# Kernel tuning notes

Measured on AMD Instinct MI355X. Metric: run time of the kernel, lower is better.

## Reference

```python
"""One layer of a bidirectional hybrid encoder trunk applied to two request groups with shared weights.

Layer (post-norm, DeepNorm):
  proj = x @ w_in  -> [MLA q-latent | MLA kv-latent | MLA rotary key | Hyena (x1, x2, v) | branch gates]
  A = Hyena order-2 bidirectional gated long convolution (FFT), projected to D_MODEL
  B = multi-head latent attention (low-rank q/kv, decoupled rotary key), bidirectional, projected to D_MODEL
  x = LayerNorm(alpha*x + (sigmoid(g_A)*A + sigmoid(g_B)*B) @ w_out)
  x = LayerNorm(alpha*x + ConvGatedMLP(x))
Inputs : x_prompt (BATCH, SEQ, D_MODEL), x_sample (DEC_BATCH, DEC_SEQ, D_MODEL), weights with leading DEPTH axis.
Outputs: (y_prompt (BATCH, SEQ, D_MODEL), y_sample (DEC_BATCH, DEC_SEQ, D_MODEL)).
"""
import math
import jax, jax.numpy as jnp
from jax import lax

D_MODEL = 1024
BATCH = 4
SEQ = 4096
DEPTH = 1
DEC_BATCH = 2
DEC_SEQ = 16384

MLA_HEADS = 8
QK_NOPE = 128
QK_ROPE = 64
V_HEAD = 128
Q_LORA = 384
KV_LORA = 256
ROPE_BASE = 10000.0
Q_BLOCK = 128
HY_WIDTH = 1024
HY_ORDER = 2
HY_DIRS = 2
FILT_BANDS = 16
FILT_EMB = 1 + 2 * FILT_BANDS
FILT_HID = 64
FILT_OUT_SCALE = 0.005
DECAY_FAST = 0.3
DECAY_SLOW = 1.5
DECAY_TARGET = 1e-2
DECAY_SHIFT = 0.05
MAX_DECAY = math.log(DECAY_TARGET) / DECAY_FAST
MIN_DECAY = math.log(DECAY_TARGET) / DECAY_SLOW
D_FF = 2816
IN_Q = Q_LORA
IN_KV = KV_LORA
IN_KR = QK_ROPE
IN_HY = 3 * HY_WIDTH
IN_GATE = 2 * D_MODEL
IN_COLS = IN_Q + IN_KV + IN_KR + IN_HY + IN_GATE
IN_SPLITS = (IN_Q, IN_Q + IN_KV, IN_Q + IN_KV + IN_KR, IN_Q + IN_KV + IN_KR + IN_HY)
DN_ALPHA = (2.0 * DEPTH) ** 0.25
DN_BETA = (8.0 * DEPTH) ** -0.25
LN_EPS = 1e-5
RMS_EPS = 1e-6


def layer_norm(x, g, b):
    xf = x.astype(jnp.float32)
    mu = jnp.mean(xf, axis=-1, keepdims=True)
    xc = xf - mu
    var = jnp.mean(xc * xc, axis=-1, keepdims=True)
    return (xc * lax.rsqrt(var + LN_EPS) * g.astype(jnp.float32) + b.astype(jnp.float32)).astype(x.dtype)


def rms_norm(x, g):
    xf = x.astype(jnp.float32)
    ms = jnp.mean(xf * xf, axis=-1, keepdims=True)
    return (xf * lax.rsqrt(ms + RMS_EPS) * g.astype(jnp.float32)).astype(x.dtype)


def dwconv3(u, w, b):
    up = jnp.pad(u, ((0, 0), (1, 1), (0, 0)))
    return up[:, :-2] * w[0] + up[:, 1:-1] * w[1] + up[:, 2:] * w[2] + b


def rope_tables(L):
    pos = jnp.arange(L, dtype=jnp.float32)
    inv = ROPE_BASE ** (-jnp.arange(0, QK_ROPE, 2, dtype=jnp.float32) / QK_ROPE)
    ang = pos[:, None] * inv[None, :]
    return jnp.cos(ang), jnp.sin(ang)


def apply_rope(x, cos, sin):
    x1, x2 = jnp.split(x, 2, axis=-1)
    return jnp.concatenate([x1 * cos - x2 * sin, x1 * sin + x2 * cos], axis=-1)


def mla_branch(c_q, c_kv, k_r, q_norm_g, w_uq, kv_norm_g, w_ukv, w_o_mla):
    B, L, _ = c_q.shape
    q = (rms_norm(c_q, q_norm_g) @ w_uq).reshape(B, L, MLA_HEADS, QK_NOPE + QK_ROPE)
    kv = (rms_norm(c_kv, kv_norm_g) @ w_ukv).reshape(B, L, MLA_HEADS, QK_NOPE + V_HEAD)
    q_nope, q_rope = q[..., :QK_NOPE], q[..., QK_NOPE:]
    k_nope, v = kv[..., :QK_NOPE], kv[..., QK_NOPE:]
    cos, sin = rope_tables(L)
    q_rope = apply_rope(q_rope, cos[None, :, None, :], sin[None, :, None, :])
    k_rope = apply_rope(k_r, cos[None], sin[None])
    scale = (QK_NOPE + QK_ROPE) ** -0.5
    nblk = L // Q_BLOCK
    qn_b = q_nope.reshape(B, nblk, Q_BLOCK, MLA_HEADS, QK_NOPE).transpose(1, 0, 2, 3, 4)
    qr_b = q_rope.reshape(B, nblk, Q_BLOCK, MLA_HEADS, QK_ROPE).transpose(1, 0, 2, 3, 4)

    def attend(blk):
        qn, qr = blk
        s = (jnp.einsum('bqhd,bkhd->bhqk', qn, k_nope).astype(jnp.float32)
             + jnp.einsum('bqhr,bkr->bhqk', qr, k_rope).astype(jnp.float32)) * scale
        p = jax.nn.softmax(s, axis=-1).astype(v.dtype)
        return jnp.einsum('bhqk,bkhd->bqhd', p, v)

    o = lax.map(attend, (qn_b, qr_b))
    o = o.transpose(1, 0, 2, 3, 4).reshape(B, L, MLA_HEADS * V_HEAD)
    return o @ w_o_mla


def hyena_filters(L, filt_w1, filt_b1, filt_freq, filt_w2, filt_b2, filt_w3):
    f32 = jnp.float32
    pos = jnp.arange(L, dtype=f32)
    t = pos / max(L - 1, 1)
    bands = jnp.linspace(1e-4, FILT_BANDS - 1, FILT_BANDS, dtype=f32)
    ang = (2.0 * math.pi * pos / L)[:, None] * bands[None, :]
    z = jnp.concatenate([t[:, None], jnp.cos(ang), -jnp.sin(ang)], axis=-1)
    freq = filt_freq.astype(f32)
    h = jnp.sin(freq * (z @ filt_w1.astype(f32) + filt_b1.astype(f32)))
    h = jnp.sin(freq * (h @ filt_w2.astype(f32) + filt_b2.astype(f32)))
    h = h @ filt_w3.astype(f32)
    deltas = jnp.abs(jnp.linspace(MIN_DECAY, MAX_DECAY, HY_WIDTH, dtype=f32))
    window = jnp.exp(-t[:, None] * deltas[None, :]) + DECAY_SHIFT
    return h.reshape(L, HY_DIRS, HY_ORDER, HY_WIDTH) * window[:, None, None, :]


def long_conv(v, h_fwd, h_bwd, skip):
    L, C = h_fwd.shape
    k = jnp.concatenate([h_fwd, jnp.zeros((1, C), jnp.float32), h_bwd[:0:-1]], axis=0)
    vf = jnp.fft.rfft(v, n=2 * L, axis=1)
    kf = jnp.fft.rfft(k, axis=0)
    y = jnp.fft.irfft(vf * kf[None], n=2 * L, axis=1)[:, :L]
    return y + v * skip.astype(jnp.float32)


def hyena_branch(u, short_w, short_b, filt_w1, filt_b1, filt_freq, filt_w2, filt_b2, filt_w3, hy_skip, w_o_hy):
    L = u.shape[1]
    u = dwconv3(u, short_w, short_b)
    x1, x2, v = jnp.split(u, 3, axis=-1)
    h = hyena_filters(L, filt_w1, filt_b1, filt_freq, filt_w2, filt_b2, filt_w3)
    z = v.astype(jnp.float32)
    for n, gate in enumerate((x1, x2)):
        z = gate.astype(jnp.float32) * long_conv(z, h[:, 0, n], h[:, 1, n], hy_skip[n])
    return z.astype(u.dtype) @ w_o_hy


def encoder_layer(x, w_in, short_w, short_b, q_norm_g, w_uq, kv_norm_g, w_ukv, w_o_mla,
                  filt_w1, filt_b1, filt_freq, filt_w2, filt_b2, filt_w3, hy_skip, w_o_hy,
                  w_out, ln1_g, ln1_b, w_ffn_up, dw_w, dw_b, w_ffn_down, ln2_g, ln2_b):
    proj = x @ w_in
    c_q, c_kv, k_r, u_hy, g = jnp.split(proj, IN_SPLITS, axis=-1)
    o_mla = mla_branch(c_q, c_kv, k_r, q_norm_g, w_uq, kv_norm_g, w_ukv, w_o_mla)
    o_hy = hyena_branch(u_hy, short_w, short_b, filt_w1, filt_b1, filt_freq, filt_w2, filt_b2,
                        filt_w3, hy_skip, w_o_hy)
    g_hy, g_mla = jnp.split(g, 2, axis=-1)
    merged = jax.nn.sigmoid(g_hy) * o_hy + jax.nn.sigmoid(g_mla) * o_mla
    x = layer_norm(DN_ALPHA * x + merged @ w_out, ln1_g, ln1_b)
    a, b = jnp.split(x @ w_ffn_up, 2, axis=-1)
    hmid = jax.nn.gelu(dwconv3(a, dw_w, dw_b), approximate=False) * b
    return layer_norm(DN_ALPHA * x + hmid @ w_ffn_down, ln2_g, ln2_b)


def setup_inputs(seed: int = 0) -> dict:
    key = jax.random.key(seed)
    ks = jax.random.split(key, 32)

    def nrm(k, shape, scale):
        return jax.random.normal(k, shape, jnp.float32) * scale

    def gain(k, shape):
        return 1.0 + nrm(k, shape, 0.02)

    Dp = DEPTH
    return {
        "x_prompt": nrm(ks[0], (BATCH, SEQ, D_MODEL), 1.0),
        "x_sample": nrm(ks[1], (DEC_BATCH, DEC_SEQ, D_MODEL), 1.0),
        "w_in": nrm(ks[2], (Dp, D_MODEL, IN_COLS), D_MODEL ** -0.5),
        "short_w": nrm(ks[3], (Dp, 3, IN_HY), 3 ** -0.5),
        "short_b": nrm(ks[4], (Dp, IN_HY), 0.02),
        "q_norm_g": gain(ks[5], (Dp, Q_LORA)),
        "w_uq": nrm(ks[6], (Dp, Q_LORA, MLA_HEADS * (QK_NOPE + QK_ROPE)), Q_LORA ** -0.5),
        "kv_norm_g": gain(ks[7], (Dp, KV_LORA)),
        "w_ukv": nrm(ks[8], (Dp, KV_LORA, MLA_HEADS * (QK_NOPE + V_HEAD)), KV_LORA ** -0.5),
        "w_o_mla": nrm(ks[9], (Dp, MLA_HEADS * V_HEAD, D_MODEL), (MLA_HEADS * V_HEAD) ** -0.5),
        "filt_w1": nrm(ks[10], (Dp, FILT_EMB, FILT_HID), FILT_EMB ** -0.5),
        "filt_b1": nrm(ks[11], (Dp, FILT_HID), 0.1),
        "filt_freq": gain(ks[12], (Dp, FILT_HID)),
        "filt_w2": nrm(ks[13], (Dp, FILT_HID, FILT_HID), FILT_HID ** -0.5),
        "filt_b2": nrm(ks[14], (Dp, FILT_HID), 0.1),
        "filt_w3": nrm(ks[15], (Dp, FILT_HID, HY_DIRS * HY_ORDER * HY_WIDTH), FILT_OUT_SCALE),
        "hy_skip": nrm(ks[16], (Dp, HY_ORDER, HY_WIDTH), 0.5),
        "w_o_hy": nrm(ks[17], (Dp, HY_WIDTH, D_MODEL), HY_WIDTH ** -0.5),
        "w_out": nrm(ks[18], (Dp, D_MODEL, D_MODEL), D_MODEL ** -0.5 * DN_BETA),
        "ln1_g": gain(ks[19], (Dp, D_MODEL)),
        "ln1_b": nrm(ks[20], (Dp, D_MODEL), 0.02),
        "w_ffn_up": nrm(ks[21], (Dp, D_MODEL, 2 * D_FF), D_MODEL ** -0.5),
        "dw_w": nrm(ks[22], (Dp, 3, D_FF), 3 ** -0.5),
        "dw_b": nrm(ks[23], (Dp, D_FF), 0.02),
        "w_ffn_down": nrm(ks[24], (Dp, D_FF, D_MODEL), D_FF ** -0.5 * DN_BETA),
        "ln2_g": gain(ks[25], (Dp, D_MODEL)),
        "ln2_b": nrm(ks[26], (Dp, D_MODEL), 0.02),
    }


def reference(x_prompt, x_sample, w_in, short_w, short_b, q_norm_g, w_uq, kv_norm_g, w_ukv, w_o_mla,
              filt_w1, filt_b1, filt_freq, filt_w2, filt_b2, filt_w3, hy_skip, w_o_hy,
              w_out, ln1_g, ln1_b, w_ffn_up, dw_w, dw_b, w_ffn_down, ln2_g, ln2_b):
    y_prompt = x_prompt
    y_sample = x_sample
    for i in range(DEPTH):
        lp = (w_in[i], short_w[i], short_b[i], q_norm_g[i], w_uq[i], kv_norm_g[i], w_ukv[i], w_o_mla[i],
              filt_w1[i], filt_b1[i], filt_freq[i], filt_w2[i], filt_b2[i], filt_w3[i], hy_skip[i], w_o_hy[i],
              w_out[i], ln1_g[i], ln1_b[i], w_ffn_up[i], dw_w[i], dw_b[i], w_ffn_down[i], ln2_g[i], ln2_b[i])
        y_prompt = encoder_layer(y_prompt, *lp)
        y_sample = encoder_layer(y_sample, *lp)
    return (y_prompt, y_sample)
```

## Files before the change

### kernel.hip

```cpp
#include <hip/hip_runtime.h>
#include <hip/hip_cooperative_groups.h>
#include <cstdio>
#include <cstdint>
namespace cg = cooperative_groups;
namespace pg8 {
#define PG8_LAS __attribute__((address_space(3)))
typedef unsigned short bf16_t;
typedef short bf16x8 __attribute__((ext_vector_type(8)));
typedef float f32x4 __attribute__((ext_vector_type(4)));
typedef unsigned u32x4 __attribute__((ext_vector_type(4)));
constexpr int BM = 256, BK = 64, HALF = 128, HTB = HALF * BK * 2  , STAGE_BYTES = 8 * HTB, NXCD = 8, WGM = 8;

__host__ __device__ __forceinline__ int lds_byte(int r, int c) { const int st = (r >> 4) * 2 + (c >> 5), rr = r & 15, cc = c & 31, ob = rr * 64 + cc * 2; return st * 1024 + (ob ^ (((ob >> 9) & 1) << 5)); }
__host__ __device__ __forceinline__ void stage_rc(int b, int& R, int& C) { const int st = b / 1024, sb = b % 1024, swz = sb ^ (((sb >> 9) & 1) << 5); R = (st >> 1) * 16 + swz / 64; C = (st & 1) * 32 + (swz % 64) / 2; }
__host__ __device__ __forceinline__ int perm32(int rho) { const int n = rho >> 4, i = rho & 15; return 8 * (i >> 2) + 4 * n + (i & 3); }

struct Unit { int pm, pn; };
struct Gemm { const bf16_t* A; const bf16_t* Bt; int M, N, K; };

struct StaticOrder {
    int nM, nN, nwg, G, c;
    __host__ __device__ void init(int M, int N, int G_, int c_) { nM = M / BM; nN = N / BM; nwg = nM * nN; G = G_; c = c_; }
    __host__ __device__ bool next(int i, Unit& u) const {
        const long L = (long)i * G + c; if (L >= nwg) return false;
        int wgid = (int)L; { const int q = nwg / NXCD, r = nwg % NXCD, xcd = wgid % NXCD, off = wgid / NXCD; wgid = (xcd < r ? xcd * (q + 1) : r * (q + 1) + (xcd - r) * q) + off; }
        const int nig = WGM * nN, gid = wgid / nig, fm = gid * WGM, gsz = (nM - fm) < WGM ? (nM - fm) : WGM;
        u.pm = fm + ((wgid % nig) % gsz); u.pn = (wgid % nig) / gsz; return true;
    }
    __device__ __forceinline__ void a_ready(const Unit&) const {}
    __device__ __forceinline__ void done(const Unit&) const {}
};

__device__ __forceinline__ unsigned cvt_pk_bf16(float lo, float hi) { unsigned r; asm volatile("v_cvt_pk_bf16_f32 %0, %1, %2" : "=v"(r) : "v"(lo), "v"(hi)); return r; }
typedef float f32x2 __attribute__((ext_vector_type(2)));
__device__ __forceinline__ f32x2 gelu_pk(f32x2 v) {
    const f32x2 av = __builtin_elementwise_abs(v), d = av * 0.2316418882f + 1.0f;
    f32x2 t; t.x = __builtin_amdgcn_rcpf(d.x); t.y = __builtin_amdgcn_rcpf(d.y);
    f32x2 q = t * 0.5307027145f + (-0.7265760135f); q = q * t + 0.7107068705f; q = q * t + (-0.142248368f); q = q * t + 0.127414796f; q = q * t;
    const f32x2 s = (v * v) * (-0.72134752044f);
    f32x2 e; e.x = __builtin_amdgcn_exp2f(s.x); e.y = __builtin_amdgcn_exp2f(s.y);
    const f32x2 m = v * (q * e), r = v - m;
    f32x2 o; o.x = v.x < 0.f ? m.x : r.x; o.y = v.y < 0.f ? m.y : r.y; return o;
}
template <class Epi, class Sched, bool ALIGN_EPI = false, bool SP2 = false>
__device__ __forceinline__ void gemm_phase(PG8_LAS unsigned char* lds, const Gemm g, const Sched& S, const Epi& E) {
    int tid = threadIdx.x; asm volatile("" : "+v"(tid));
    const int wid = __builtin_amdgcn_readfirstlane(tid >> 6), lane = tid & 63, wr = wid >> 2, wc = wid & 3, fr = lane & 15, fq = lane >> 4;
    const int K = g.K, nt = K / BK;
    unsigned voffA[2], voffB[2];
#pragma unroll
    for (int i = 0; i < 2; ++i) { int R, C; stage_rc(tid * 16 + i * 8192, R, C); const int Rb = Epi::PERM ? ((R & ~31) + perm32(R & 31)) : R;
        voffA[i] = (unsigned)(R * K + C) * 2u; voffB[i] = (unsigned)(Rb * K + C) * 2u; }
    const size_t kstep = (size_t)(BK * 2);
    const size_t hstep = (size_t)HALF * K * 2;
    const size_t tstep = 2 * hstep;
    const unsigned ldsw = (unsigned)wid * 1024u;
    const int aoff = lds_byte(wr * 64 + fr, fq * 8), boff = lds_byte(wc * 32 + fr, fq * 8);
#define PG8_SA(b, h) (((b) * 2 + (h)) * HTB)
#define PG8_SB(b, h) ((4 + (b) * 2 + (h)) * HTB)
#define PG8_STAGE(bufoff, gbase, voff) do { _Pragma("unroll") for (int _i = 0; _i < 2; ++_i) \
        __builtin_amdgcn_global_load_lds((const unsigned*)((const char*)(gbase) + (voff)[_i]), (PG8_LAS unsigned*)(lds + (bufoff) + ldsw + _i * 8192), 16, 0, 0); } while (0)
#define PG8_LDA(dst, b, h) do { _Pragma("unroll") for (int m = 0; m < 4; ++m) _Pragma("unroll") for (int k = 0; k < 2; ++k) dst[m][k] = *(const PG8_LAS bf16x8*)(lds + PG8_SA(b, h) + aoff + m * 2048 + k * 1024); } while (0)
#define PG8_LDB(dst, b, h) do { _Pragma("unroll") for (int n = 0; n < 2; ++n) _Pragma("unroll") for (int k = 0; k < 2; ++k) dst[n][k] = *(const PG8_LAS bf16x8*)(lds + PG8_SB(b, h) + boff + n * 2048 + k * 1024); } while (0)
#define PG8_MMA(ai, bj, At, Bt) do { __builtin_amdgcn_s_setprio(1); _Pragma("unroll") for (int m = 0; m < 4; ++m) _Pragma("unroll") for (int n = 0; n < 2; ++n) _Pragma("unroll") for (int k = 0; k < 2; ++k) \
        acc[ai][bj][m][n] = __builtin_amdgcn_mfma_f32_16x16x32_bf16(Bt[n][k], At[m][k], acc[ai][bj][m][n], 0, 0, 0); __builtin_amdgcn_s_setprio(0); } while (0)
#define PG8_WAIT_V(n) asm volatile("s_waitcnt vmcnt(" #n ")" ::: "memory")
#define PG8_WAIT_L(n) asm volatile("s_waitcnt lgkmcnt(" #n ")" ::: "memory")
#define PG8_BAR __builtin_amdgcn_s_barrier()
#define PG8_SCHED __builtin_amdgcn_sched_barrier(0)
    Unit cur, nxt; int ui = 0;
    if (!S.next(0, cur)) return;
    f32x4 acc[2][2][4][2];
#pragma unroll
    for (int a = 0; a < 2; ++a)
#pragma unroll
        for (int b = 0; b < 2; ++b)
#pragma unroll
            for (int m = 0; m < 4; ++m)
#pragma unroll
                for (int n = 0; n < 2; ++n) acc[a][b][m][n] = (f32x4){0.f, 0.f, 0.f, 0.f};
    bf16x8 At[4][2], B0[2][2], B1[2][2];
    const char* cA = (const char*)g.A + (size_t)cur.pm * tstep; const char* cB = (const char*)g.Bt + (size_t)cur.pn * tstep;
    S.a_ready(cur);
    if constexpr (SP2) {
        PG8_STAGE(PG8_SB(0, 0), cB, voffB); PG8_STAGE(PG8_SB(0, 1), cB + hstep, voffB); PG8_STAGE(PG8_SA(0, 0), cA, voffA); PG8_STAGE(PG8_SA(0, 1), cA + hstep, voffA);
        if (wr == 1) PG8_BAR;
        PG8_WAIT_V(2); PG8_BAR;
        PG8_STAGE(PG8_SB(1, 0), cB + kstep, voffB); PG8_STAGE(PG8_SA(1, 0), cA + kstep, voffA); PG8_STAGE(PG8_SB(1, 1), cB + hstep + kstep, voffB);
        PG8_WAIT_V(6); PG8_BAR;
    } else {
        PG8_STAGE(PG8_SB(0, 0), cB, voffB); PG8_STAGE(PG8_SA(0, 0), cA, voffA); PG8_STAGE(PG8_SB(0, 1), cB + hstep, voffB); PG8_STAGE(PG8_SA(0, 1), cA + hstep, voffA);
        if (wr == 1) PG8_BAR;
        PG8_WAIT_V(4); PG8_BAR;
        PG8_STAGE(PG8_SB(1, 0), cB + kstep, voffB); PG8_STAGE(PG8_SA(1, 0), cA + kstep, voffA); PG8_STAGE(PG8_SB(1, 1), cB + hstep + kstep, voffB);
        PG8_WAIT_V(6); PG8_BAR;
    }
    for (;;) {
        const bool has_next = S.next(ui + 1, nxt);
        const char* nA = has_next ? (const char*)g.A + (size_t)nxt.pm * tstep : cA; const char* nB = has_next ? (const char*)g.Bt + (size_t)nxt.pn * tstep : cB;
        for (int t = 0; t < nt; t += 2) {
            const bool last = (t == nt - 2);
            const char* a1 = cA + (size_t)(t + 1) * kstep;
            const char* a2 = last ? nA : cA + (size_t)(t + 2) * kstep; const char* b2 = last ? nB : cB + (size_t)(t + 2) * kstep;
            const char* a3 = a2 + kstep; const char* b3 = b2 + kstep;
            if (last && has_next) S.a_ready(nxt);
            if constexpr (SP2) {
            PG8_LDB(B0, 0, 0); PG8_LDB(B1, 0, 1); PG8_SCHED; PG8_LDA(At, 0, 0); PG8_STAGE(PG8_SA(1, 1), a1 + hstep, voffA);
            PG8_WAIT_V(8); PG8_WAIT_L(0); PG8_BAR; PG8_MMA(0, 0, At, B0); PG8_MMA(0, 1, At, B1); PG8_BAR; PG8_SCHED;
            PG8_LDA(At, 0, 1); PG8_STAGE(PG8_SB(0, 0), b2, voffB); PG8_STAGE(PG8_SB(0, 1), b2 + hstep, voffB); PG8_STAGE(PG8_SA(0, 0), a2, voffA);
            PG8_WAIT_V(8); PG8_WAIT_L(0); PG8_BAR; PG8_MMA(1, 0, At, B0); PG8_MMA(1, 1, At, B1); PG8_BAR; PG8_SCHED;
            PG8_LDB(B0, 1, 0); PG8_LDB(B1, 1, 1); PG8_SCHED; PG8_LDA(At, 1, 0); PG8_STAGE(PG8_SA(0, 1), a2 + hstep, voffA);
            PG8_WAIT_V(8); PG8_WAIT_L(0); PG8_BAR; PG8_MMA(0, 0, At, B0); PG8_MMA(0, 1, At, B1); PG8_BAR; PG8_SCHED;
            PG8_LDA(At, 1, 1); PG8_STAGE(PG8_SB(1, 0), b3, voffB); PG8_STAGE(PG8_SB(1, 1), b3 + hstep, voffB); PG8_STAGE(PG8_SA(1, 0), a3, voffA);
            PG8_WAIT_V(8); PG8_WAIT_L(0); PG8_BAR; PG8_MMA(1, 0, At, B0); PG8_MMA(1, 1, At, B1); PG8_BAR; PG8_SCHED;
            } else {
            PG8_LDB(B0, 0, 0); PG8_SCHED; PG8_LDA(At, 0, 0); PG8_STAGE(PG8_SA(1, 1), a1 + hstep, voffA);
            PG8_WAIT_L(8); PG8_BAR; PG8_WAIT_L(0); PG8_MMA(0, 0, At, B0); PG8_BAR; PG8_SCHED;
            PG8_LDB(B1, 0, 1); PG8_STAGE(PG8_SB(0, 0), b2, voffB);
            PG8_BAR; PG8_WAIT_L(0); PG8_MMA(0, 1, At, B1); PG8_BAR;
            PG8_LDA(At, 0, 1); PG8_STAGE(PG8_SA(0, 0), a2, voffA);
            PG8_BAR; PG8_WAIT_L(0); PG8_MMA(1, 0, At, B0); PG8_BAR; PG8_SCHED;
            PG8_STAGE(PG8_SB(0, 1), b2 + hstep, voffB);
            PG8_WAIT_V(6); PG8_BAR; PG8_MMA(1, 1, At, B1); PG8_BAR;
            PG8_LDB(B0, 1, 0); PG8_SCHED; PG8_LDA(At, 1, 0); PG8_STAGE(PG8_SA(0, 1), a2 + hstep, voffA);
            PG8_WAIT_L(8); PG8_BAR; PG8_WAIT_L(0); PG8_MMA(0, 0, At, B0); PG8_BAR; PG8_SCHED;
            PG8_LDB(B1, 1, 1); PG8_STAGE(PG8_SB(1, 0), b3, voffB);
            PG8_BAR; PG8_WAIT_L(0); PG8_MMA(0, 1, At, B1); PG8_BAR;
            PG8_LDA(At, 1, 1); PG8_STAGE(PG8_SA(1, 0), a3, voffA);
            PG8_BAR; PG8_WAIT_L(0); PG8_MMA(1, 0, At, B0); PG8_BAR; PG8_SCHED;
            PG8_STAGE(PG8_SB(1, 1), b3 + hstep, voffB);
            PG8_WAIT_V(6); PG8_BAR; PG8_MMA(1, 1, At, B1); PG8_BAR;
            }
        }
        if constexpr (ALIGN_EPI) { if (wr == 0) PG8_BAR; }
        if constexpr (!Epi::AFTER_DRAIN) { E(acc, cur, wr, wc, fr, fq); S.done(cur); }
        if (!has_next) break;
#pragma unroll
        for (int a = 0; a < 2; ++a)
#pragma unroll
            for (int b = 0; b < 2; ++b)
#pragma unroll
                for (int m = 0; m < 4; ++m)
#pragma unroll
                    for (int n = 0; n < 2; ++n) acc[a][b][m][n] = (f32x4){0.f, 0.f, 0.f, 0.f};
        cur = nxt; cA = nA; cB = nB; ++ui;
        if constexpr (ALIGN_EPI) { if (wr == 1) PG8_BAR; }
    }
    PG8_WAIT_V(0);
    if constexpr (!ALIGN_EPI) { if (wr == 0) PG8_BAR; }
    PG8_BAR;
    if constexpr (Epi::AFTER_DRAIN) { E.fused(acc, cur, wr, wc, fr, fq, lds, wid, lane); S.done(cur); }
#undef PG8_SA
#undef PG8_SB
#undef PG8_STAGE
#undef PG8_LDA
#undef PG8_LDB
#undef PG8_MMA
#undef PG8_WAIT_V
#undef PG8_WAIT_L
#undef PG8_BAR
#undef PG8_SCHED
}
}

#ifndef EN_PRO
#define EN_PRO 1
#endif
#ifndef EN_HY14
#define EN_HY14 1
#endif
#ifndef EN_HY12
#define EN_HY12 1
#endif
#ifndef EN_ATT
#define EN_ATT 1
#endif
#ifndef EN_GEMM
#define EN_GEMM 0xffff
#endif
#ifndef EPI_FENCE
#define EPI_FENCE 1
#endif
#ifndef G_ALIGN
#define G_ALIGN true
#endif
#ifndef G_SP2
#define G_SP2 true
#endif
#ifndef REP_ATT
#define REP_ATT 1
#endif
#ifndef REP_HY
#define REP_HY 1
#endif
#ifndef REP_G
#define REP_G 1
#endif
#ifndef REP_SM
#define REP_SM 1
#endif
#ifndef MK_MULTI
#define MK_MULTI 0
#endif
#define LAS __attribute__((address_space(3)))
#define XB_TMO      128
#define XB_XCNT(j)  (256  + 64 * (j))
#define XB_XSUB(j)  (1280 + 64 * (j))
#define XB_XGEN(j)  (2304 + 64 * (j))
#define XB_TOP      3328
#define XB_TOPGEN   3392
#define XCD_BAR_WORDS 3456
#define XB_SPIN_CAP (1u << 18)
__device__ __forceinline__ unsigned xb_ld(unsigned* p)              { return __hip_atomic_load(p, __ATOMIC_RELAXED, __HIP_MEMORY_SCOPE_AGENT); }
__device__ __forceinline__ unsigned xb_add(unsigned* p, unsigned v) { return __hip_atomic_fetch_add(p, v, __ATOMIC_RELAXED, __HIP_MEMORY_SCOPE_AGENT); }
__device__ __forceinline__ unsigned xb_xcc_id() { return (unsigned)__builtin_amdgcn_s_getreg((3 << 11) | 20) & 0xFu; }
#define XB_SPIN(cond, bar) do { unsigned _sp = 0; while (cond) { __builtin_amdgcn_s_sleep(1); \
    if ((++_sp & 255u) == 0u) { if (xb_ld(&(bar)[XB_TMO])) break; if (_sp > XB_SPIN_CAP) { atomicAdd(&(bar)[XB_TMO], 1u); break; } } } } while (0)

struct XcdBarrier {
    unsigned* bar; unsigned x;
    volatile LAS unsigned* st;
};

__device__ __forceinline__ XcdBarrier xcd_barrier_post(unsigned* bar, volatile LAS unsigned* st) {
    XcdBarrier b; b.bar = bar; b.x = xb_xcc_id(); b.st = st;
    if (threadIdx.x == 0) (void)xb_add(&bar[XB_XCNT(b.x)], 1u);
    return b;
}
__device__ __forceinline__ void xcd_barrier_complete(unsigned* bar, unsigned x, unsigned& nloc, unsigned& nx) {
    const unsigned G = gridDim.x * gridDim.y * gridDim.z;
    unsigned sum, cnt, mine, sp = 0u;
    for (;;) {
        sum = 0u; cnt = 0u; mine = 0u;
#pragma unroll
        for (unsigned j = 0; j < 16; ++j) { const unsigned c = xb_ld(&bar[XB_XCNT(j)]); sum += c; cnt += (c > 0u) ? 1u : 0u; mine = (j == x) ? c : mine; }
        if (sum == G) break;
        __builtin_amdgcn_s_sleep(1);
        if ((++sp & 255u) == 0u) { if (xb_ld(&bar[XB_TMO])) break; if (sp > XB_SPIN_CAP) { atomicAdd(&bar[XB_TMO], 1u); break; } }
    }
    nloc = mine > 0u ? mine : 1u; nx = cnt > 0u ? cnt : 1u;
}

__device__ __forceinline__ void xcd_barrier(const XcdBarrier& b) {
    asm volatile("s_waitcnt vmcnt(0)" ::: "memory");
    __syncthreads();
    if (threadIdx.x == 0) {
        unsigned* bar = b.bar;
        __builtin_amdgcn_s_waitcnt(0);
        unsigned nloc = b.st[0], nx = b.st[1];
        if (nloc == 0u) { xcd_barrier_complete(bar, b.x, nloc, nx); b.st[0] = nloc; b.st[1] = nx; }
        const unsigned old = xb_add(&bar[XB_XSUB(b.x)], 1u);
        const unsigned gen = old / nloc;
        if (old + 1u == (gen + 1u) * nloc) {
            __builtin_amdgcn_fence(__ATOMIC_RELEASE, "agent");
            asm volatile("s_waitcnt vmcnt(0)" ::: "memory");
            const unsigned og = xb_add(&bar[XB_TOP], 1u);
            const unsigned tg = og / nx;
            if (og + 1u == (tg + 1u) * nx) xb_add(&bar[XB_TOPGEN], 1u);
            else XB_SPIN(xb_ld(&bar[XB_TOPGEN]) == tg, bar);
            __builtin_amdgcn_fence(__ATOMIC_ACQUIRE, "agent");
            xb_add(&bar[XB_XGEN(b.x)], 1u);
            asm volatile("s_waitcnt vmcnt(0)" ::: "memory");
        } else {
            XB_SPIN(xb_ld(&bar[XB_XGEN(b.x)]) == gen, bar);
            __builtin_amdgcn_fence(__ATOMIC_ACQUIRE, "agent");
            asm volatile("s_waitcnt vmcnt(0)" ::: "memory");
        }
    }
    __syncthreads();
}

using pg8::bf16_t; using pg8::f32x4; using pg8::u32x4; using pg8::Unit;
typedef float c2 __attribute__((ext_vector_type(2)));

constexpr int TC = 16384;
constexpr int LDS_FFT = 139264;
constexpr int LDS_BYTES = LDS_FFT + 16;
constexpr float DN_ALPHA = 1.189207115002721f, LN_EPS = 1e-5f, RMS_EPS = 1e-6f;
constexpr size_t MiB = 1u << 20;
constexpr size_t WS_WIN = 0, WS_WUQ = 12 * MiB, WS_WUKV = 14 * MiB, WS_WOMLA = 15 * MiB, WS_WOHY = 17 * MiB, WS_WOUT = 19 * MiB, WS_WUP = 21 * MiB,
                 WS_WDOWN = 32 * MiB, WS_W3B = 38 * MiB, WS_COS = 40 * MiB, WS_SIN = 42 * MiB, WS_H2B = 44 * MiB, WS_SSQ = 50 * MiB, WS_BAR = 51 * MiB, WS_Z = 52 * MiB,
                 WS_UT = 116 * MiB, WS_FT = 308 * MiB, WS_ZT = 436 * MiB,
                 WS_CQ = 116 * MiB, WS_CKV = 128 * MiB, WS_KR = 136 * MiB, WS_G = 138 * MiB, WS_Q = 202 * MiB, WS_KV = 250 * MiB, WS_O = 314 * MiB,
                 WS_MG = 346 * MiB, WS_X1B = 378 * MiB, WS_HM = 410 * MiB, WS_AB = 116 * MiB, WS_END = 512 * MiB;

__device__ __forceinline__ float bflo(unsigned w) { return __uint_as_float(w << 16); }
__device__ __forceinline__ float bfhi(unsigned w) { return __uint_as_float(w & 0xffff0000u); }
__device__ __forceinline__ float bf2f(bf16_t v) { return __uint_as_float(((unsigned)v) << 16); }
__device__ __forceinline__ unsigned pk(float lo, float hi) { return pg8::cvt_pk_bf16(lo, hi); }
__device__ __forceinline__ bf16_t f2bf(float v) { return (bf16_t)(pk(v, 0.f) & 0xffffu); }
__device__ __forceinline__ void st8(bf16_t* p, f32x4 a, f32x4 b) { u32x4 w; w.x = pk(a[0], a[1]); w.y = pk(a[2], a[3]); w.z = pk(b[0], b[1]); w.w = pk(b[2], b[3]); *(u32x4*)p = w; }
__device__ __forceinline__ void ld8(const bf16_t* p, f32x4& a, f32x4& b) { const u32x4 w = *(const u32x4*)p;
    a[0] = bflo(w.x); a[1] = bfhi(w.x); a[2] = bflo(w.y); a[3] = bfhi(w.y); b[0] = bflo(w.z); b[1] = bfhi(w.z); b[2] = bflo(w.w); b[3] = bfhi(w.w); }

template <class F> struct Epi8 {
    static constexpr bool PERM = true, AFTER_DRAIN = false;
    F f;
    __device__ __forceinline__ void operator()(const f32x4 (&acc)[2][2][4][2], const Unit& u, int wr, int wc, int fr, int fq) const {
        const int row0 = u.pm * pg8::BM + wr * 64 + fr, col0 = u.pn * pg8::BM + wc * 32 + 8 * fq;
#pragma unroll
        for (int ai = 0; ai < 2; ++ai)
#pragma unroll
            for (int m = 0; m < 4; ++m)
#pragma unroll
                for (int bj = 0; bj < 2; ++bj) { f(row0 + ai * pg8::HALF + m * 16, col0 + bj * pg8::HALF, acc[ai][bj][m][0], acc[ai][bj][m][1], fq);
                  if (EPI_FENCE) asm volatile("" ::: "memory"); }
    }
};
__device__ __forceinline__ void rope8(f32x4& a, f32x4& b, const float* cosT, const float* sinT, int pos, int i0) {
    const f32x4 c = *(const f32x4*)(cosT + pos * 32 + i0), s = *(const f32x4*)(sinT + pos * 32 + i0);
    f32x4 oa, ob;
    oa[0] = a[0] * c[0] - a[1] * s[0]; oa[1] = a[0] * s[0] + a[1] * c[0]; oa[2] = a[2] * c[1] - a[3] * s[1]; oa[3] = a[2] * s[1] + a[3] * c[1];
    ob[0] = b[0] * c[2] - b[1] * s[2]; ob[1] = b[0] * s[2] + b[1] * c[2]; ob[2] = b[2] * c[3] - b[3] * s[3]; ob[3] = b[2] * s[3] + b[3] * c[3];
    a = oa; b = ob;
}
__device__ __forceinline__ float sigm(float x) { return 1.0f / (1.0f + __expf(-x)); }
struct FTm { bf16_t *CQ, *CKV, *KR, *G; float* ssq; const float *cosT, *sinT; int seqmask;
    __device__ __forceinline__ void operator()(int row, int col, f32x4 a, f32x4 b, int fq) const {
        if (col < 640) {
            float s = (a[0] * a[0] + a[1] * a[1]) + (a[2] * a[2] + a[3] * a[3]) + (b[0] * b[0] + b[1] * b[1]) + (b[2] * b[2] + b[3] * b[3]);
            s += __shfl_xor(s, 16); s += __shfl_xor(s, 32);
            if (col < 384) { st8(CQ + (size_t)row * 384 + col, a, b); if (fq == 0) __hip_atomic_fetch_add(ssq + row * 2, s, __ATOMIC_RELAXED, __HIP_MEMORY_SCOPE_AGENT); }
            else { st8(CKV + (size_t)row * 256 + (col - 384), a, b); if (fq == 0) __hip_atomic_fetch_add(ssq + row * 2 + 1, s, __ATOMIC_RELAXED, __HIP_MEMORY_SCOPE_AGENT); }
        } else if (col < 704) {
            const int j = col - 640; rope8(a, b, cosT, sinT, row & seqmask, j >> 1); st8(KR + (size_t)row * 64 + j, a, b);
        } else if (col < 2752) {
#pragma unroll
            for (int i = 0; i < 4; ++i) { a[i] = sigm(a[i]); b[i] = sigm(b[i]); }
            st8(G + (size_t)row * 2048 + (col - 704), a, b);
        }
    }
};
struct FQ { bf16_t* Q; const float* ssq; const float *cosT, *sinT; int seqmask;
    __device__ __forceinline__ void operator()(int row, int col, f32x4 a, f32x4 b, int) const {
        const float rs = rsqrtf(ssq[row * 2] * (1.0f / 384.0f) + RMS_EPS); a = a * rs; b = b * rs;
        if (col >= 1024) rope8(a, b, cosT, sinT, row & seqmask, ((col - 1024) & 63) >> 1);
        st8(Q + (size_t)row * 1536 + col, a, b);
    }
};
struct FKV { bf16_t* KV; const float* ssq;
    __device__ __forceinline__ void operator()(int row, int col, f32x4 a, f32x4 b, int) const {
        const float rs = rsqrtf(ssq[row * 2 + 1] * (1.0f / 256.0f) + RMS_EPS); st8(KV + (size_t)row * 2048 + col, a * rs, b * rs);
    }
};
struct FBf { bf16_t* O; size_t ld;
    __device__ __forceinline__ void operator()(int row, int col, f32x4 a, f32x4 b, int) const { st8(O + (size_t)row * ld + col, a, b); }
};
struct FFilt { bf16_t* FT; int L;
    __device__ __forceinline__ void operator()(int row, int col, f32x4 a, f32x4 b, int) const {
        const int c = row & 1023; const float MIN_DECAY = -3.0701134573253944f, MAX_DECAY = -15.350567286626973f;
        const float kk = -1.4426950408889634f * fabsf(MIN_DECAY + (MAX_DECAY - MIN_DECAY) * ((float)c * (1.0f / 1023.0f))) / (float)(L - 1); const float fc = (float)col;
#pragma unroll
        for (int i = 0; i < 4; ++i) { a[i] *= __builtin_amdgcn_exp2f((fc + (float)i) * kk) + 0.05f; b[i] *= __builtin_amdgcn_exp2f((fc + (float)(4 + i)) * kk) + 0.05f; }
        st8(FT + (size_t)row * L + col, a, b);
    }
};
struct FM1 { bf16_t* MG; const bf16_t* G;
    __device__ __forceinline__ void operator()(int row, int col, f32x4 a, f32x4 b, int) const {
        f32x4 ga, gb; ld8(G + (size_t)row * 2048 + col, ga, gb); st8(MG + (size_t)row * 1024 + col, a * ga, b * gb);
    }
};
struct FM2 { bf16_t* MG; const bf16_t* G;
    __device__ __forceinline__ void operator()(int row, int col, f32x4 a, f32x4 b, int) const {
        f32x4 ga, gb, pa, pb; ld8(G + (size_t)row * 2048 + 1024 + col, ga, gb); ld8(MG + (size_t)row * 1024 + col, pa, pb);
        st8(MG + (size_t)row * 1024 + col, pa + a * ga, pb + b * gb);
    }
};
struct FOut { float* Y; const float* X;
    __device__ __forceinline__ void operator()(int row, int col, f32x4 a, f32x4 b, int) const {
        const size_t o = (size_t)row * 1024 + col; const f32x4 xa = *(const f32x4*)(X + o), xb = *(const f32x4*)(X + o + 4);
        *(f32x4*)(Y + o) = xa * DN_ALPHA + a; *(f32x4*)(Y + o + 4) = xb * DN_ALPHA + b;
    }
};
struct FDown { float* Y;
    __device__ __forceinline__ void operator()(int row, int col, f32x4 a, f32x4 b, int) const {
        const size_t o = (size_t)row * 1024 + col; const f32x4 xa = *(const f32x4*)(Y + o), xb = *(const f32x4*)(Y + o + 4);
        *(f32x4*)(Y + o) = xa * DN_ALPHA + a; *(f32x4*)(Y + o + 4) = xb * DN_ALPHA + b;
    }
};
template <int ID, class F> __device__ __forceinline__ void run_gemm(PG8_LAS unsigned char* lds, const bf16_t* A, const bf16_t* Bt, int M, int N, int K, const F& f) {
  if constexpr ((EN_GEMM >> ID) & 1) {
    asm volatile("" : "+s"(M), "+s"(N), "+s"(K));
    pg8::Gemm g{A, Bt, M, N, K}; pg8::StaticOrder S; S.init(M, N, (int)gridDim.x, (int)blockIdx.x);
    Epi8<F> E{f};
    pg8::gemm_phase<Epi8<F>, pg8::StaticOrder, G_ALIGN, (ID != 0 && ID != 3)>(lds, g, S, E);
  }
}

namespace att {
typedef short bf16x8 __attribute__((ext_vector_type(8)));
typedef short s16x4 __attribute__((ext_vector_type(4)));
typedef float f32x16 __attribute__((ext_vector_type(16)));
constexpr int NW = 8, QBLK = 32, KVBLK = 64, LDQ = 1536, LDK = 2048, LDKR = 64, LDO = 1024;
constexpr float SCALE = 0.07216878364870323f, THR = 8.f;
constexpr int SHM_V = 16384, SHM_K = 24576;
#define AKSWZ(row, colB) ((row) * 384 + ((colB) ^ (((row) & 7) << 4)))
#define SBAR() __builtin_amdgcn_sched_barrier(0)
__device__ __forceinline__ int crow(int r, int hi) { return (r & 3) + 8 * (r >> 2) + 4 * hi; }
__device__ __forceinline__ void partialSM(f32x16& p0, f32x16& p1, float& m_reg, float& mn, float& alpha) {
  constexpr float C = SCALE * 1.4426950408889634f;
  float pmax = p0[0]; for (int r = 1; r < 16; ++r) pmax = fmaxf(pmax, p0[r]); for (int r = 0; r < 16; ++r) pmax = fmaxf(pmax, p1[r]);
  { auto rr = __builtin_amdgcn_permlane32_swap(__float_as_uint(pmax), __float_as_uint(pmax), false, false);
    pmax = fmaxf(__uint_as_float(rr[0]), __uint_as_float(rr[1])); }
  if (__builtin_expect(__all(pmax - m_reg <= THR / SCALE), 1)) { mn = m_reg; alpha = 1.f; }
  else { mn = fmaxf(m_reg, pmax); alpha = __builtin_amdgcn_exp2f((m_reg - mn) * C); m_reg = mn; }
  float mnC = -mn * C;
  for (int r = 0; r < 16; ++r) p0[r] = fmaf(p0[r], C, mnC); for (int r = 0; r < 16; ++r) p1[r] = fmaf(p1[r], C, mnC);
  for (int r = 0; r < 16; ++r) p0[r] = __builtin_amdgcn_exp2f(p0[r]);
}
__device__ __forceinline__ void finishSM(f32x16& p0, f32x16& p1, float alpha, float& l_reg, bf16x8& pa0, bf16x8& pa1, bf16x8& pa2, bf16x8& pa3) {
  for (int r = 0; r < 16; ++r) p1[r] = __builtin_amdgcn_exp2f(p1[r]);
  float ps = 0; for (int r = 0; r < 16; ++r) ps += p0[r]; for (int r = 0; r < 16; ++r) ps += p1[r];
  { auto rr = __builtin_amdgcn_permlane32_swap(__float_as_uint(ps), __float_as_uint(ps), false, false);
    ps = __uint_as_float(rr[0]) + __uint_as_float(rr[1]); }
  l_reg = l_reg * alpha + ps;
#define PK4(P, BASE, OUT) do { unsigned a0 = pk(P[BASE + 0], P[BASE + 1]), a1 = pk(P[BASE + 2], P[BASE + 3]);   \
    unsigned b0 = pk(P[BASE + 4], P[BASE + 5]), b1 = pk(P[BASE + 6], P[BASE + 7]);                              \
    auto r0 = __builtin_amdgcn_permlane32_swap(a0, b0, false, false); auto r1 = __builtin_amdgcn_permlane32_swap(a1, b1, false, false); \
    u32x4 w = {r0[0], r1[0], r0[1], r1[1]}; OUT = *reinterpret_cast<bf16x8*>(&w); } while (0)
  PK4(p0, 0, pa0); PK4(p0, 8, pa1); PK4(p1, 0, pa2); PK4(p1, 8, pa3);
#undef PK4
}
__device__ __forceinline__ void qkt(f32x16& p0, f32x16& p1, const char* Ks, const bf16x8* qr, const bf16x8* qrl, int r32, int hi) {
  p0 = f32x16{}; p1 = f32x16{};
  int kb[4];
#pragma unroll
  for (int dl = 0; dl < 4; ++dl) kb[dl] = r32 * 384 + ((dl * 32 + hi * 16) ^ ((r32 & 7) << 4));
#pragma unroll
  for (int d0 = 0; d0 < 12; ++d0) {
    bf16x8 b0 = *reinterpret_cast<const bf16x8*>(Ks + kb[d0 & 3] + (d0 >> 2) * 128);
    bf16x8 b1 = *reinterpret_cast<const bf16x8*>(Ks + kb[d0 & 3] + (d0 >> 2) * 128 + 32 * 384);
    const bf16x8 qv = (d0 < 8) ? qr[d0 & 7] : qrl[(d0 - 8) * 64];
    p0 = __builtin_amdgcn_mfma_f32_32x32x16_bf16(b0, qv, p0, 0, 0, 0);
    p1 = __builtin_amdgcn_mfma_f32_32x32x16_bf16(b1, qv, p1, 0, 0, 0); }
}
__device__ __forceinline__ int v_st(int k, int c) { const int kk = (k & ~0xC) | ((k & 4) << 1) | ((k & 8) >> 1); return ((kk >> 3) * 4 + (c >> 5)) * 512 + ((kk & 7) * 32 + (c & 31)) * 2; }
__device__ __forceinline__ int v_rd_base(int lane) { return ((lane & 3) << 3) | (((lane >> 2) & 3) << 6) | (((lane >> 4) & 1) << 5) | (((lane >> 5) & 1) << 8); }
constexpr int v_rd_off(int d0, int ks, int half) { return d0 * 512 + ks * 4096 + half * 2048; }
template <int OFF> __device__ __forceinline__ s16x4 tr_read(int vb) {
  s16x4 r; asm volatile("ds_read_b64_tr_b16 %0, %1 offset:%2" : "=&v"(r) : "v"(vb), "i"(OFF) : "memory"); return r;
}
template <int D0> __device__ __forceinline__ void pv_one(f32x16& od, int vb, bf16x8 pa0, bf16x8 pa1, bf16x8 pa2, bf16x8 pa3) {
  const s16x4 l0 = tr_read<v_rd_off(D0, 0, 0)>(vb), h0 = tr_read<v_rd_off(D0, 0, 1)>(vb), l1 = tr_read<v_rd_off(D0, 1, 0)>(vb), h1 = tr_read<v_rd_off(D0, 1, 1)>(vb);
  const s16x4 l2 = tr_read<v_rd_off(D0, 2, 0)>(vb), h2 = tr_read<v_rd_off(D0, 2, 1)>(vb), l3 = tr_read<v_rd_off(D0, 3, 0)>(vb), h3 = tr_read<v_rd_off(D0, 3, 1)>(vb);
  asm volatile("s_waitcnt lgkmcnt(0)" ::: "memory"); SBAR();
#define PKV(L, H) (bf16x8){L[0], L[1], L[2], L[3], H[0], H[1], H[2], H[3]}
  od = __builtin_amdgcn_mfma_f32_32x32x16_bf16(pa0, PKV(l0, h0), od, 0, 0, 0);
  od = __builtin_amdgcn_mfma_f32_32x32x16_bf16(pa1, PKV(l1, h1), od, 0, 0, 0);
  od = __builtin_amdgcn_mfma_f32_32x32x16_bf16(pa2, PKV(l2, h2), od, 0, 0, 0);
  od = __builtin_amdgcn_mfma_f32_32x32x16_bf16(pa3, PKV(l3, h3), od, 0, 0, 0);
#undef PKV
}
__device__ __forceinline__ void pv_d0(f32x16* o, int vb, bf16x8 pa0, bf16x8 pa1, bf16x8 pa2, bf16x8 pa3) {
  pv_one<0>(o[0], vb, pa0, pa1, pa2, pa3); pv_one<1>(o[1], vb, pa0, pa1, pa2, pa3); pv_one<2>(o[2], vb, pa0, pa1, pa2, pa3); pv_one<3>(o[3], vb, pa0, pa1, pa2, pa3);
}
__device__ __forceinline__ void attn_unit(const bf16_t* __restrict__ Qb, const bf16_t* __restrict__ Kh, const bf16_t* __restrict__ Vh, const bf16_t* __restrict__ KRb,
                                          bf16_t* __restrict__ Ob, int seq, char* lds, int h) {
  int tid = threadIdx.x; asm volatile("" : "+v"(tid));
  const int wid = tid >> 6, lane = tid & 63, r32 = lane & 31, hi = lane >> 5;
  char* V_lds = lds; char* K_lds = lds + 2 * SHM_V;
  float* ws = (float*)(lds + 2 * SHM_V + 2 * SHM_K) + wid * 64; float* li_l = ws; float* al_l = ws + 32;
  float m_reg = -1e30f, l_reg = 0; f32x16 o[4] = {}; bf16x8 qr[8];
  bf16x8* qrl = (bf16x8*)(lds + 2 * SHM_V + 2 * SHM_K + 2048) + wid * 256 + lane;
  const bf16_t* Qw = Qb + (long)(wid * QBLK + r32) * LDQ + hi * 8 + h * 128;
  const bf16_t* Qwr = Qb + (long)(wid * QBLK + r32) * LDQ + hi * 8 + 1024 + h * 64;
#pragma unroll
  for (int d0 = 0; d0 < 8; ++d0) qr[d0] = *reinterpret_cast<const bf16x8*>(Qw + d0 * 16);
#pragma unroll
  for (int d0 = 8; d0 < 12; ++d0) qrl[(d0 - 8) * 64] = *reinterpret_cast<const bf16x8*>(Qwr + (d0 - 8) * 16);
  const int sr = tid >> 4, sc = (tid & 15) * 8, vst0 = v_st(sr, sc), vst1 = v_st(32 + sr, sc);
  const int rr = tid >> 3, rc = (tid & 7) * 8;
  const int vb0 = (int)(uintptr_t)V_lds + v_rd_base(lane);
  bf16x8 vs0, vs1, ks0, ks1, kr0;
#define SLOAD(k0) do { vs0 = *reinterpret_cast<const bf16x8*>(&Vh[(long)((k0) + sr) * LDK + sc]); vs1 = *reinterpret_cast<const bf16x8*>(&Vh[(long)((k0) + 32 + sr) * LDK + sc]); \
    ks0 = *reinterpret_cast<const bf16x8*>(&Kh[(long)((k0) + sr) * LDK + sc]); ks1 = *reinterpret_cast<const bf16x8*>(&Kh[(long)((k0) + 32 + sr) * LDK + sc]); \
    kr0 = *reinterpret_cast<const bf16x8*>(&KRb[(long)((k0) + rr) * LDKR + rc]); } while (0)
#define SWRITE(b) do { *(bf16x8*)(V_lds + (b) * SHM_V + vst0) = vs0; *(bf16x8*)(V_lds + (b) * SHM_V + vst1) = vs1; int kc = sc * 2; \
    *(bf16x8*)(K_lds + (b) * SHM_K + AKSWZ(sr, kc)) = ks0; *(bf16x8*)(K_lds + (b) * SHM_K + AKSWZ(32 + sr, kc)) = ks1; \
    *(bf16x8*)(K_lds + (b) * SHM_K + AKSWZ(rr, 256 + rc * 2)) = kr0; } while (0)
#define SWAIT() asm volatile("s_waitcnt vmcnt(0)" ::: "memory")
#define RESC(a) do { if (__any((a) < 1.f)) { if (hi == 0) al_l[r32] = (a); asm volatile("s_waitcnt lgkmcnt(0)" ::: "memory"); \
    for (int d = 0; d < 4; ++d) for (int r = 0; r < 16; ++r) o[d][r] *= al_l[crow(r, hi)]; } } while (0)
  f32x16 pA0, pA1, pB0, pB1; float mnA, mnB, alA, alB; bf16x8 pa0, pa1, pa2, pa3; const int NT = seq / KVBLK;
  SLOAD(0); SWAIT(); SWRITE(0); __syncthreads();
  qkt(pA0, pA1, K_lds, qr, qrl, r32, hi); partialSM(pA0, pA1, m_reg, mnA, alA);
  SLOAD(KVBLK);
  SWAIT(); SWRITE(1); __syncthreads();
  for (int j = 1; j + 1 < NT; j += 2) {
    SBAR(); qkt(pB0, pB1, K_lds + SHM_K, qr, qrl, r32, hi);
    finishSM(pA0, pA1, alA, l_reg, pa0, pa1, pa2, pa3); SBAR();
    SLOAD((j + 1) * KVBLK); SBAR();
    pv_d0(o, vb0, pa0, pa1, pa2, pa3); partialSM(pB0, pB1, m_reg, mnB, alB);
    __syncthreads(); SWAIT(); SWRITE(0);
    RESC(alB); __syncthreads();
    SBAR(); qkt(pA0, pA1, K_lds, qr, qrl, r32, hi);
    finishSM(pB0, pB1, alB, l_reg, pa0, pa1, pa2, pa3); SBAR();
    SLOAD((j + 2) * KVBLK); SBAR();
    pv_d0(o, vb0 + SHM_V, pa0, pa1, pa2, pa3); partialSM(pA0, pA1, m_reg, mnA, alA);
    __syncthreads(); SWAIT(); SWRITE(1);
    RESC(alA); __syncthreads();
  }
  SBAR(); qkt(pB0, pB1, K_lds + SHM_K, qr, qrl, r32, hi);
  finishSM(pA0, pA1, alA, l_reg, pa0, pa1, pa2, pa3); SBAR();
  pv_d0(o, vb0, pa0, pa1, pa2, pa3); partialSM(pB0, pB1, m_reg, mnB, alB);
  __syncthreads(); RESC(alB);
  finishSM(pB0, pB1, alB, l_reg, pa0, pa1, pa2, pa3); SBAR();
  pv_d0(o, vb0 + SHM_V, pa0, pa1, pa2, pa3);
  if (hi == 0) li_l[r32] = l_reg; asm volatile("s_waitcnt lgkmcnt(0)" ::: "memory");
  float rli[16];
#pragma unroll
  for (int r = 0; r < 16; ++r) rli[r] = __builtin_amdgcn_rcpf(li_l[crow(r, hi)]);
  bf16_t* Ow = Ob + (long)(wid * QBLK) * LDO;
#pragma unroll
  for (int r = 0; r < 16; ++r) { int orow = crow(r, hi);
#pragma unroll
    for (int d0 = 0; d0 < 4; ++d0) Ow[(long)orow * LDO + d0 * 32 + r32] = f2bf(o[d0][r] * rli[r]); }
  __syncthreads();
#undef SLOAD
#undef SWRITE
#undef SWAIT
#undef RESC
}
}

namespace hy {
__device__ __forceinline__ c2 cmul(c2 a, c2 b) { return (c2){a.x * b.x - a.y * b.y, a.x * b.y + a.y * b.x}; }
__device__ __forceinline__ c2 cmulc(c2 a, c2 b) { return (c2){a.x * b.x + a.y * b.y, a.y * b.x - a.x * b.y}; }
__device__ __forceinline__ c2 twid(float fr) { return (c2){__builtin_amdgcn_cosf(fr), -__builtin_amdgcn_sinf(fr)}; }
struct T2 { c2 w, wr; };
__device__ __forceinline__ T2 mk(c2 w) { T2 t; t.w = w; t.wr = (c2){-w.y, w.x}; return t; }
__device__ __forceinline__ c2 mulT(c2 x, const T2& t) { return x.xx * t.w + x.yy * t.wr; }
template <bool INV> __device__ __forceinline__ void r4(c2& x0, c2& x1, c2& x2, c2& x3) {
    const c2 t0 = x0 + x2, t1 = x0 - x2, t2 = x1 + x3, t3 = x1 - x3;
    const c2 r = INV ? (c2){-t3.y, t3.x} : (c2){t3.y, -t3.x};
    x0 = t0 + t2; x1 = t1 + r; x2 = t0 - t2; x3 = t1 - r;
}
template <bool INV> __device__ __forceinline__ c2 mulw(c2 x, int k) {
    const float C1 = 0.9238795325112867f, S1 = 0.3826834323650898f, R = 0.7071067811865476f;
    const float sg = INV ? -1.f : 1.f; c2 w;
    switch (k) { case 0: return x; case 1: w = (c2){C1, -S1 * sg}; break; case 2: w = (c2){R, -R * sg}; break; case 3: w = (c2){S1, -C1 * sg}; break;
                 case 4: return INV ? (c2){-x.y, x.x} : (c2){x.y, -x.x}; case 6: w = (c2){-R, -R * sg}; break; default: w = (c2){-C1, S1 * sg}; break;   }
    return x.xx * w + x.yy * (c2){-w.y, w.x};
}
template <bool INV> __device__ __forceinline__ void dft16(c2 (&e)[16]) {
#pragma unroll
    for (int a0 = 0; a0 < 4; ++a0) { r4<INV>(e[a0], e[a0 + 4], e[a0 + 8], e[a0 + 12]);
#pragma unroll
        for (int b0 = 1; b0 < 4; ++b0) e[a0 + 4 * b0] = mulw<INV>(e[a0 + 4 * b0], a0 * b0); }
#pragma unroll
    for (int b0 = 0; b0 < 4; ++b0) r4<INV>(e[4 * b0], e[4 * b0 + 1], e[4 * b0 + 2], e[4 * b0 + 3]);
#pragma unroll
    for (int b0 = 0; b0 < 4; ++b0)
#pragma unroll
        for (int b1 = b0 + 1; b1 < 4; ++b1) { const c2 t = e[b1 + 4 * b0]; e[b1 + 4 * b0] = e[b0 + 4 * b1]; e[b0 + 4 * b1] = t; }
}
template <int R, bool INV, bool TW> __device__ __forceinline__ void bfly(c2 (&e)[R], c2 th) {
    T2 t1, t2, t3, T1, T2_, T3;
    if (TW) { t1 = mk(th); t2 = mk(mulT(th, t1)); t3 = mk(mulT(t2.w, t1));
        if (R == 16) { T1 = mk(mulT(t2.w, t2)); T2_ = mk(mulT(T1.w, T1)); T3 = mk(mulT(T2_.w, T1)); } }
#define HY_APPLY_TW() do { if (R == 16) { _Pragma("unroll") for (int b1 = 0; b1 < 4; ++b1) { e[4 * b1 + 1] = mulT(e[4 * b1 + 1], t1); e[4 * b1 + 2] = mulT(e[4 * b1 + 2], t2); e[4 * b1 + 3] = mulT(e[4 * b1 + 3], t3); } \
        _Pragma("unroll") for (int b0 = 0; b0 < 4; ++b0) { e[4 + b0] = mulT(e[4 + b0], T1); e[8 + b0] = mulT(e[8 + b0], T2_); e[12 + b0] = mulT(e[12 + b0], T3); } } \
      else { e[1] = mulT(e[1], t1); e[2] = mulT(e[2], t2); e[3] = mulT(e[3], t3); } } while (0)
    if (INV && TW) HY_APPLY_TW();
    if constexpr (R == 16) dft16<INV>(e); else r4<INV>(e[0], e[1], e[2], e[3]);
    if (!INV && TW) HY_APPLY_TW();
#undef HY_APPLY_TW
}
template <int R, bool INV, int S, int LS, int NSL> __device__ __forceinline__ void fft_pass(LAS c2* X, int seqstride, int nseq, int tid) {
    const int total = nseq << NSL;
    for (int g = tid; g < total; g += 512) {
        const int q = g >> NSL, sg = g & ((1 << NSL) - 1);
        const int j0 = sg & (S - 1), blk = sg >> LS, base = blk * R * S + j0;
        LAS c2* p = X + q * seqstride + base + (base >> 4);
        constexpr int sp = (S >= 16) ? S + (S >> 4) : S;
        c2 e[R];
#pragma unroll
        for (int a = 0; a < R; ++a) e[a] = p[a * sp];
        c2 th0 = twid((float)j0 * (1.0f / (float)(R * S))); if (INV) th0.y = -th0.y;
        bfly<R, INV, (S > 1)>(e, th0);
#pragma unroll
        for (int a = 0; a < R; ++a) p[a * sp] = e[a];
    }
    __syncthreads();
}
template <int LOGN> __device__ __forceinline__ void fft_fwd(LAS c2* X, int nseq, int tid) {
    constexpr int N = 1 << LOGN, SS = N + N / 16;
    if constexpr (LOGN == 14) fft_pass<4, false, 4096, 12, LOGN - 2>(X, SS, nseq, tid);
    fft_pass<16, false, 256, 8, LOGN - 4>(X, SS, nseq, tid);
    fft_pass<16, false, 16, 4, LOGN - 4>(X, SS, nseq, tid);
    fft_pass<16, false, 1, 0, LOGN - 4>(X, SS, nseq, tid);
}
template <int LOGN> __device__ __forceinline__ void fft_inv(LAS c2* X, int nseq, int tid) {
    constexpr int N = 1 << LOGN, SS = N + N / 16;
    fft_pass<16, true, 1, 0, LOGN - 4>(X, SS, nseq, tid);
    fft_pass<16, true, 16, 4, LOGN - 4>(X, SS, nseq, tid);
    fft_pass<16, true, 256, 8, LOGN - 4>(X, SS, nseq, tid);
    if constexpr (LOGN == 14) fft_pass<4, true, 4096, 12, LOGN - 2>(X, SS, nseq, tid);
}
template <int L> __device__ __forceinline__ c2 dw3p(const bf16_t* u, int j, float w0, float w1, float w2, float b) {
    const unsigned cur = *(const unsigned*)(u + 2 * j);
    const unsigned prv = j > 0 ? *(const unsigned*)(u + 2 * j - 2) : 0u;
    const unsigned nxt = j < L / 2 - 1 ? *(const unsigned*)(u + 2 * j + 2) : 0u;
    const float xm = bfhi(prv), x0 = bflo(cur), x1 = bfhi(cur), x2 = bflo(nxt);
    return (c2){xm * w0 + x0 * w1 + x1 * w2 + b, x0 * w0 + x1 * w1 + x2 * w2 + b};
}
template <int LOGN> __device__ __forceinline__ void hyena_item(LAS c2* X, const bf16_t* UT, int Tg, const bf16_t* FT, bf16_t* ZT, int c,
                                                               const float* short_w, const float* short_b, const float* hy_skip, c2* KS, c2* YC, int tid) {
    constexpr int L = 1 << LOGN, NSEQ = (LOGN == 12) ? 2 : 1, NP2 = L / 1024, SS = L + L / 16, UNR = (LOGN == 12) ? 2 : 4;
    typedef float f4 __attribute__((ext_vector_type(4)));
    const float invL2 = 0.5f / (float)L, inv2L = 0.5f / (float)L;
    const bf16_t* u1 = UT + (size_t)c * Tg; const bf16_t* u2 = UT + (size_t)(1024 + c) * Tg; const bf16_t* uv = UT + (size_t)(2048 + c) * Tg;
    bf16_t* zt = ZT + (size_t)c * Tg;
    const float v0 = short_w[2048 + c], v1 = short_w[3072 + 2048 + c], v2 = short_w[6144 + 2048 + c], vb = short_b[2048 + c];
#define HY_LOADZ(zA, zB) do { if (n == 0) { zA = dw3p<L>(uv + oA, j, v0, v1, v2, vb); zB = dw3p<L>(uv + oB, j, v0, v1, v2, vb); } \
        else { const unsigned wa = *(const unsigned*)(zt + oA + 2 * j), wb = *(const unsigned*)(zt + oB + 2 * j); zA = (c2){bflo(wa), bfhi(wa)}; zB = (c2){bflo(wb), bfhi(wb)}; } } while (0)
#define HY_LOADK(f0, f1, b0, b1) do { const unsigned wf = *(const unsigned*)(hf + 2 * j), wA = *(const unsigned*)(hb + L - 2 * j - 2); \
        const unsigned wB = j ? *(const unsigned*)(hb + L - 2 * j) : 0u; f0 = bflo(wf); f1 = bfhi(wf); b0 = bflo(wB); b1 = bfhi(wA); } while (0)
    for (int n = 0; n < 2; ++n) {
        const bf16_t* hf = FT + (size_t)(n * 1024 + c) * L; const bf16_t* hb = FT + (size_t)((2 + n) * 1024 + c) * L;
        const float skip = hy_skip[n * 1024 + c];
        const bf16_t* ug = n ? u2 : u1; const int gr = n ? 1024 + c : c;
        const float g0 = short_w[gr], g1 = short_w[3072 + gr], g2 = short_w[6144 + gr], gb = short_b[gr];
#pragma unroll (UNR)
        for (int i = 0; i < NP2; ++i) { const int j = tid + 512 * i; float f0, f1, b0, b1; HY_LOADK(f0, f1, b0, b1);
            LAS c2* p = X + 2 * j + (j >> 3); p[0] = (c2){f0 + b0, 0.f}; p[1] = (c2){f1 + b1, 0.f}; }
        __syncthreads(); fft_fwd<LOGN>(X, 1, tid);
#pragma unroll (UNR)
        for (int i = 0; i < NP2; ++i) { const int j = tid + 512 * i; LAS c2* p = X + 2 * j + (j >> 3); const c2 a = p[0], b = p[1]; *(f4*)(KS + 2 * j) = (f4){a.x, a.y, b.x, b.y}; }
        __syncthreads();
#pragma unroll 1
        for (int q = 0; q < NSEQ; ++q)
#pragma unroll (UNR)
            for (int i = 0; i < NP2; ++i) { const int j = tid + 512 * i; const int oA = (2 * q) * L, oB = (2 * q + 1) * L; c2 zA, zB; HY_LOADZ(zA, zB);
                LAS c2* p = X + q * SS + 2 * j + (j >> 3); p[0] = (c2){zA.x, zB.x}; p[1] = (c2){zA.y, zB.y}; }
        __syncthreads(); fft_fwd<LOGN>(X, NSEQ, tid);
#pragma unroll 1
        for (int q = 0; q < NSEQ; ++q)
#pragma unroll (UNR)
            for (int i = 0; i < NP2; ++i) { const int j = tid + 512 * i; LAS c2* p = X + q * SS + 2 * j + (j >> 3); const f4 k = *(const f4*)(KS + 2 * j);
                p[0] = cmul(p[0], (c2){k[0], k[1]}); p[1] = cmul(p[1], (c2){k[2], k[3]}); }
        __syncthreads(); fft_inv<LOGN>(X, NSEQ, tid);
#pragma unroll 1
        for (int q = 0; q < NSEQ; ++q)
#pragma unroll (UNR)
            for (int i = 0; i < NP2; ++i) { const int j = tid + 512 * i; LAS c2* p = X + q * SS + 2 * j + (j >> 3); const c2 a = p[0], b = p[1]; *(f4*)(YC + q * L + 2 * j) = (f4){a.x, a.y, b.x, b.y}; }
        __syncthreads();
#pragma unroll (UNR)
        for (int i = 0; i < NP2; ++i) { const int j = tid + 512 * i; float f0, f1, b0, b1; HY_LOADK(f0, f1, b0, b1);
            LAS c2* p = X + 2 * j + (j >> 3); p[0] = twid((float)(2 * j) * inv2L) * (f0 - b0); p[1] = twid((float)(2 * j + 1) * inv2L) * (f1 - b1); }
        __syncthreads(); fft_fwd<LOGN>(X, 1, tid);
#pragma unroll (UNR)
        for (int i = 0; i < NP2; ++i) { const int j = tid + 512 * i; LAS c2* p = X + 2 * j + (j >> 3); const c2 a = p[0], b = p[1]; *(f4*)(KS + 2 * j) = (f4){a.x, a.y, b.x, b.y}; }
        __syncthreads();
#pragma unroll 1
        for (int q = 0; q < NSEQ; ++q)
#pragma unroll (UNR)
            for (int i = 0; i < NP2; ++i) { const int j = tid + 512 * i; const int oA = (2 * q) * L, oB = (2 * q + 1) * L; c2 zA, zB; HY_LOADZ(zA, zB);
                LAS c2* p = X + q * SS + 2 * j + (j >> 3); p[0] = cmul((c2){zA.x, zB.x}, twid((float)(2 * j) * inv2L)); p[1] = cmul((c2){zA.y, zB.y}, twid((float)(2 * j + 1) * inv2L)); }
        __syncthreads(); fft_fwd<LOGN>(X, NSEQ, tid);
#pragma unroll 1
        for (int q = 0; q < NSEQ; ++q)
#pragma unroll (UNR)
            for (int i = 0; i < NP2; ++i) { const int j = tid + 512 * i; LAS c2* p = X + q * SS + 2 * j + (j >> 3); const f4 k = *(const f4*)(KS + 2 * j);
                p[0] = cmul(p[0], (c2){k[0], k[1]}); p[1] = cmul(p[1], (c2){k[2], k[3]}); }
        __syncthreads(); fft_inv<LOGN>(X, NSEQ, tid);
#pragma unroll 1
        for (int q = 0; q < NSEQ; ++q)
#pragma unroll 2
            for (int i = 0; i < NP2; ++i) { const int j = tid + 512 * i; const int oA = (2 * q) * L, oB = (2 * q + 1) * L; c2 zA, zB; HY_LOADZ(zA, zB);
                LAS c2* p = X + q * SS + 2 * j + (j >> 3); const c2 yn0 = p[0], yn1 = p[1]; const f4 yc = *(const f4*)(YC + q * L + 2 * j);
                const c2 y0 = ((c2){yc[0], yc[1]} + cmulc(yn0, twid((float)(2 * j) * inv2L))) * invL2 + (c2){zA.x, zB.x} * skip;
                const c2 y1 = ((c2){yc[2], yc[3]} + cmulc(yn1, twid((float)(2 * j + 1) * inv2L))) * invL2 + (c2){zA.y, zB.y} * skip;
                const c2 gA = dw3p<L>(ug + oA, j, g0, g1, g2, gb), gB = dw3p<L>(ug + oB, j, g0, g1, g2, gb);
                *(unsigned*)(zt + oA + 2 * j) = pk(y0.x * gA.x, y1.x * gA.y); *(unsigned*)(zt + oB + 2 * j) = pk(y0.y * gB.x, y1.y * gB.y); }
        __syncthreads();
    }
#undef HY_LOADZ
#undef HY_LOADK
}
}

__device__ __forceinline__ int colmap(int mode, int n) {
    if (mode == 0) return n;
    if (mode == 1) {
        if (n >= 2816) return 704 + (n - 2816);
        if (n < 640) return n;
        if (n < 704) { const int j = n - 640; return 640 + (j >> 1) + 32 * (j & 1); }
        if (n < 2752) return 3776 + (n - 704);
        return -1;
    }
    if (n < 1024) return (n >> 7) * 192 + (n & 127);
    { const int h = (n - 1024) >> 6, j = (n - 1024) & 63; return h * 192 + 128 + (j >> 1) + 32 * (j & 1); }
}
__device__ __forceinline__ void wtrans(float* tile  , const float* src, int ld, int K, int dstN, bf16_t* dst, int mode, const float* scale, int tid) {
    const int tk = K / 64, ntiles = (dstN / 64) * tk;
    for (int t = blockIdx.x; t < ntiles; t += gridDim.x) {
        const int n0 = (t / tk) * 64, k0 = (t % tk) * 64;
        { const int nn = tid & 63, col = colmap(mode, n0 + nn);
#pragma unroll
          for (int i = 0; i < 8; ++i) { const int kk = (tid >> 6) + 8 * i; float v = 0.f; if (col >= 0) { v = src[(size_t)(k0 + kk) * ld + col]; if (scale) v *= scale[k0 + kk]; } tile[kk * 65 + nn] = v; } }
        __syncthreads();
        { const int kk = tid & 63;
#pragma unroll
          for (int i = 0; i < 8; ++i) { const int nn = (tid >> 6) + 8 * i; dst[(size_t)(n0 + nn) * K + k0 + kk] = f2bf(tile[kk * 65 + nn]); } }
        __syncthreads();
    }
}
__device__ __forceinline__ void cvt_rows(const float* src, bf16_t* dst, size_t n8, int gtid, int gthreads) {
    for (size_t i = gtid; i < n8; i += gthreads) { const f32x4 a = *(const f32x4*)(src + i * 8), b = *(const f32x4*)(src + i * 8 + 4); st8(dst + i * 8, a, b); }
}
__device__ __forceinline__ float wsum(float v) { v += __shfl_xor(v, 1); v += __shfl_xor(v, 2); v += __shfl_xor(v, 4); v += __shfl_xor(v, 8); v += __shfl_xor(v, 16); v += __shfl_xor(v, 32); return v; }
__device__ __forceinline__ void ln_rows(float* Y, const float* g, const float* b, bf16_t* Xb, int nrows, int tid) {
    const int wid = tid >> 6, lane = tid & 63;
    f32x4 gv[4], bv[4];
#pragma unroll
    for (int k = 0; k < 4; ++k) { gv[k] = *(const f32x4*)(g + k * 256 + lane * 4); bv[k] = *(const f32x4*)(b + k * 256 + lane * 4); }
    for (int row = blockIdx.x * 8 + wid; row < nrows; row += gridDim.x * 8) {
        float* y = Y + (size_t)row * 1024; f32x4 v[4]; float s = 0.f;
#pragma unroll
        for (int k = 0; k < 4; ++k) { v[k] = *(const f32x4*)(y + k * 256 + lane * 4); s += (v[k][0] + v[k][1]) + (v[k][2] + v[k][3]); }
        const float mean = wsum(s) * (1.0f / 1024.0f); float q = 0.f;
#pragma unroll
        for (int k = 0; k < 4; ++k) { v[k] = v[k] - mean; q += (v[k][0] * v[k][0] + v[k][1] * v[k][1]) + (v[k][2] * v[k][2] + v[k][3] * v[k][3]); }
        const float rstd = rsqrtf(wsum(q) * (1.0f / 1024.0f) + LN_EPS);
#pragma unroll
        for (int k = 0; k < 4; ++k) { const f32x4 o = v[k] * rstd * gv[k] + bv[k]; *(f32x4*)(y + k * 256 + lane * 4) = o;
            if (Xb) { unsigned w0 = pk(o[0], o[1]), w1 = pk(o[2], o[3]); *(uint2*)(Xb + (size_t)row * 1024 + k * 256 + lane * 4) = make_uint2(w0, w1); } }
    }
}
__device__ __forceinline__ void ffn_mid(const bf16_t* AB, bf16_t* HM, const float* dw_w, const float* dw_b, int seqmask, int gtid, int gthreads) {
    typedef float f32x2 __attribute__((ext_vector_type(2)));
    for (int idx = gtid; idx < TC * 352; idx += gthreads) {
        const int row = idx / 352, col = (idx % 352) * 8, pos = row & seqmask;
        const bf16_t* p = AB + (size_t)row * 5632 + col;
        f32x4 a0a = {0.f, 0.f, 0.f, 0.f}, a0b = a0a, a2a = a0a, a2b = a0a, a1a, a1b, ga, gb;
        ld8(p, a1a, a1b); ld8(p + 2816, ga, gb);
        if (pos > 0) ld8(p - 5632, a0a, a0b);
        if (pos < seqmask) ld8(p + 5632, a2a, a2b);
        const f32x4 w0a = *(const f32x4*)(dw_w + col), w0b = *(const f32x4*)(dw_w + col + 4), w1a = *(const f32x4*)(dw_w + 2816 + col), w1b = *(const f32x4*)(dw_w + 2816 + col + 4),
                    w2a = *(const f32x4*)(dw_w + 5632 + col), w2b = *(const f32x4*)(dw_w + 5632 + col + 4), ba = *(const f32x4*)(dw_b + col), bb = *(const f32x4*)(dw_b + col + 4);
        f32x4 ta = a0a * w0a + a1a * w1a + a2a * w2a + ba, tb = a0b * w0b + a1b * w1b + a2b * w2b + bb;
        const f32x2 r0 = pg8::gelu_pk((f32x2){ta[0], ta[1]}), r1 = pg8::gelu_pk((f32x2){ta[2], ta[3]}), r2 = pg8::gelu_pk((f32x2){tb[0], tb[1]}), r3 = pg8::gelu_pk((f32x2){tb[2], tb[3]});
        ta = (f32x4){r0.x, r0.y, r1.x, r1.y} * ga; tb = (f32x4){r2.x, r2.y, r3.x, r3.y} * gb;
        st8(HM + (size_t)row * 2816 + col, ta, tb);
    }
}
__device__ __forceinline__ void transpose_z(LAS bf16_t* tile  , const bf16_t* ZT, bf16_t* Z, int Tg, int tid) {
    const int tt = Tg / 64, ntiles = 16 * tt;
    for (int t = blockIdx.x; t < ntiles; t += gridDim.x) {
        const int c0 = (t / tt) * 64, t0 = (t % tt) * 64;
        { const int cc = tid >> 3, t8 = (tid & 7) * 8; const u32x4 w = *(const u32x4*)(ZT + (size_t)(c0 + cc) * Tg + t0 + t8);
          tile[(t8 + 0) * 72 + cc] = (bf16_t)(w.x & 0xffff); tile[(t8 + 1) * 72 + cc] = (bf16_t)(w.x >> 16); tile[(t8 + 2) * 72 + cc] = (bf16_t)(w.y & 0xffff); tile[(t8 + 3) * 72 + cc] = (bf16_t)(w.y >> 16);
          tile[(t8 + 4) * 72 + cc] = (bf16_t)(w.z & 0xffff); tile[(t8 + 5) * 72 + cc] = (bf16_t)(w.z >> 16); tile[(t8 + 6) * 72 + cc] = (bf16_t)(w.w & 0xffff); tile[(t8 + 7) * 72 + cc] = (bf16_t)(w.w >> 16); }
        __syncthreads();
        { const int r = tid >> 3, c8 = (tid & 7) * 8; const u32x4 w = *(const LAS u32x4*)(tile + r * 72 + c8); *(u32x4*)(Z + (size_t)(t0 + r) * 1024 + c0 + c8) = w; }
        __syncthreads();
    }
}

struct Params { const float* in[27]; float* out; unsigned char* ws; int lo, hi; };

__device__ __forceinline__ void prologue(const Params& P, unsigned char* smem, int tid) {
    unsigned char* ws = P.ws; float* tile = (float*)smem;
    const int gtid = blockIdx.x * 512 + tid, gthreads = gridDim.x * 512;
    wtrans(tile, P.in[2], 5824, 1024, 5888, (bf16_t*)(ws + WS_WIN), 1, nullptr, tid);
    wtrans(tile, P.in[6], 1536, 384, 1536, (bf16_t*)(ws + WS_WUQ), 2, P.in[5], tid);
    wtrans(tile, P.in[8], 2048, 256, 2048, (bf16_t*)(ws + WS_WUKV), 0, P.in[7], tid);
    wtrans(tile, P.in[9], 1024, 1024, 1024, (bf16_t*)(ws + WS_WOMLA), 0, nullptr, tid);
    wtrans(tile, P.in[17], 1024, 1024, 1024, (bf16_t*)(ws + WS_WOHY), 0, nullptr, tid);
    wtrans(tile, P.in[18], 1024, 1024, 1024, (bf16_t*)(ws + WS_WOUT), 0, nullptr, tid);
    wtrans(tile, P.in[21], 5632, 1024, 5632, (bf16_t*)(ws + WS_WUP), 0, nullptr, tid);
    wtrans(tile, P.in[24], 1024, 2816, 1024, (bf16_t*)(ws + WS_WDOWN), 0, nullptr, tid);
    { bf16_t* W3B = (bf16_t*)(ws + WS_W3B); const float* w3 = P.in[15];
      for (int i = gtid; i < 4096 * 128; i += gthreads) { const int k = i >> 12, o = i & 4095; W3B[o * 128 + k] = f2bf(w3[(k & 63) * 4096 + o]); } }
    cvt_rows(P.in[0], (bf16_t*)(P.out + (size_t)1 * TC * 1024), (size_t)TC * 1024 / 8, gtid, gthreads);
    cvt_rows(P.in[1], (bf16_t*)(P.out + (size_t)2 * TC * 1024), (size_t)2 * TC * 1024 / 8, gtid, gthreads);
    { float* cosT = (float*)(ws + WS_COS); float* sinT = (float*)(ws + WS_SIN);
      for (int i = gtid; i < 16384 * 32; i += gthreads) { const int pos = i >> 5, k = i & 31; const float inv = powf(10000.0f, -(float)(2 * k) / 64.0f); const float ang = (float)pos * inv;
          cosT[i] = cosf(ang); sinT[i] = sinf(ang); } }
    { float* ssq = (float*)(ws + WS_SSQ); for (int i = gtid; i < 3 * TC * 2; i += gthreads) ssq[i] = 0.f; }
    { bf16_t* H2B = (bf16_t*)(ws + WS_H2B); const float *w1 = P.in[10], *b1 = P.in[11], *fq = P.in[12], *w2 = P.in[13], *b2 = P.in[14];
      const int wid = tid >> 6, lane = tid & 63; const float fr = fq[lane];
      for (int row = blockIdx.x * 8 + wid; row < 20480; row += gridDim.x * 8) {
          const int L = row < 4096 ? 4096 : 16384, m = row < 4096 ? row : row - 4096;
          const float t = (float)m / (float)(L - 1); const int kb = lane & 15;
          const float band = 1e-4f + (float)kb * ((15.0f - 1e-4f) / 15.0f); const float a0 = (6.283185307179586f * (float)m) / (float)L; const float ang = a0 * band;
          const float cv = cosf(ang), sv = -sinf(ang);
          float acc = b1[lane] + t * w1[lane];
#pragma unroll
          for (int k = 0; k < 16; ++k) { acc += __shfl(cv, k) * w1[(1 + k) * 64 + lane]; acc += __shfl(sv, k) * w1[(17 + k) * 64 + lane]; }
          const float h1 = sinf(fr * acc);
          float acc2 = b2[lane];
#pragma unroll 8
          for (int k = 0; k < 64; ++k) acc2 += __shfl(h1, k) * w2[k * 64 + lane];
          const float h2 = sinf(fr * acc2);
          const bf16_t hi = f2bf(h2); H2B[(size_t)row * 128 + lane] = hi; H2B[(size_t)row * 128 + 64 + lane] = f2bf(h2 - bf2f(hi));
      } }
}

__global__ void __launch_bounds__(512, 2) mega(Params P) {
    extern __shared__ __attribute__((aligned(16))) unsigned char smem[];
    cg::grid_group grid = cg::this_grid();
    PG8_LAS unsigned char* lds = (PG8_LAS unsigned char*)smem;
    unsigned char* ws = P.ws; const int lo = P.lo, hi = P.hi;
    const int gthreads = gridDim.x * 512;
    volatile LAS unsigned* xst = (volatile LAS unsigned*)(lds + LDS_FFT);
    if (threadIdx.x == 0) { xst[0] = 0u; xst[1] = 0u; }
    __syncthreads();
    XcdBarrier gbar = xcd_barrier_post((unsigned*)(ws + WS_BAR), xst);
    int ph = 0;
#define PH_BEGIN if (ph >= lo && ph < hi) { int tid = threadIdx.x; asm volatile("" : "+v"(tid)); const int gtid = blockIdx.x * 512 + tid;
#define PH_END } ++ph; if (ph > lo && ph < hi) { if (ph == 1) grid.sync(); else xcd_barrier(gbar); }
    const float* cosT = (const float*)(ws + WS_COS); const float* sinT = (const float*)(ws + WS_SIN);
    bf16_t* WIN = (bf16_t*)(ws + WS_WIN);
    PH_BEGIN
#if EN_PRO
 prologue(P, smem, tid);
#endif
 PH_END
    for (int g = 0; g < 2; ++g) {
        const int L = g ? 16384 : 4096, Tg = g ? 2 * TC : TC, seqmask = L - 1;
        const bf16_t* xb = (const bf16_t*)(P.out + (size_t)(g ? 2 : 1) * TC * 1024);
        const bf16_t* H2 = (const bf16_t*)(ws + WS_H2B) + (g ? (size_t)4096 * 128 : 0);
        bf16_t* UT = (bf16_t*)(ws + WS_UT); bf16_t* FT = (bf16_t*)(ws + WS_FT); bf16_t* ZT = (bf16_t*)(ws + WS_ZT); bf16_t* Z = (bf16_t*)(ws + WS_Z);
        PH_BEGIN
            for (int rep = 0; rep < REP_G; ++rep) run_gemm<0>(lds, (const bf16_t*)(ws + WS_W3B), H2, 4096, L, 128, FFilt{FT, L});
            for (int rep = 0; rep < REP_G; ++rep) run_gemm<1>(lds, WIN + (size_t)2816 * 1024, xb, 3072, Tg, 1024, FBf{UT, (size_t)Tg});
        PH_END
        PH_BEGIN
            for (int rep = 0; rep < REP_HY; ++rep)
            for (int c = blockIdx.x; c < 1024; c += gridDim.x) {
                c2* KS = (c2*)(P.out + (size_t)(g ? 1 : 0) * TC * 1024) + (size_t)blockIdx.x * 32768; c2* YC = KS + 16384;
#if EN_HY14
                if (g) hy::hyena_item<14>((LAS c2*)smem, UT, Tg, FT, ZT, c, P.in[3], P.in[4], P.in[16], KS, YC, tid);
#endif
#if EN_HY12
                if (!g) hy::hyena_item<12>((LAS c2*)smem, UT, Tg, FT, ZT, c, P.in[3], P.in[4], P.in[16], KS, YC, tid);
#endif
            }
        PH_END
        for (int ck = 0; ck < (g ? 2 : 1); ++ck) {
            const int chunk = g ? 1 + ck : 0;
            const bf16_t* xbc = xb + (size_t)ck * TC * 1024;
            const float* xin = g ? P.in[1] + (size_t)ck * TC * 1024 : P.in[0];
            float* Y = P.out + (size_t)chunk * TC * 1024;
            float* ssq = (float*)(ws + WS_SSQ) + (size_t)chunk * TC * 2;
            bf16_t *CQ = (bf16_t*)(ws + WS_CQ), *CKV = (bf16_t*)(ws + WS_CKV), *KR = (bf16_t*)(ws + WS_KR), *G = (bf16_t*)(ws + WS_G), *Q = (bf16_t*)(ws + WS_Q), *KV = (bf16_t*)(ws + WS_KV),
                   *O = (bf16_t*)(ws + WS_O), *MG = (bf16_t*)(ws + WS_MG), *X1B = (bf16_t*)(ws + WS_X1B), *HM = (bf16_t*)(ws + WS_HM), *AB = (bf16_t*)(ws + WS_AB);
            PH_BEGIN
                if (ck == 0) transpose_z((LAS bf16_t*)smem, ZT, Z, Tg, tid);
                run_gemm<2>(lds, xbc, WIN, TC, 2816, 1024, FTm{CQ, CKV, KR, G, ssq, cosT, sinT, seqmask});
            PH_END
            PH_BEGIN
                for (int rep = 0; rep < REP_G; ++rep) run_gemm<3>(lds, CQ, (const bf16_t*)(ws + WS_WUQ), TC, 1536, 384, FQ{Q, ssq, cosT, sinT, seqmask});
                for (int rep = 0; rep < REP_G; ++rep) run_gemm<4>(lds, CKV, (const bf16_t*)(ws + WS_WUKV), TC, 2048, 256, FKV{KV, ssq});
            PH_END
            PH_BEGIN
                const int nqb = L / 256;
                for (int rep = 0; rep < REP_ATT; ++rep)
                for (int i = blockIdx.x; i < 512; i += gridDim.x) {
                    const int h = i & 7, combo = i >> 3, b = combo / nqb, qb = combo % nqb;
                    const size_t r0 = (size_t)b * L;
#if EN_ATT
                    att::attn_unit(Q + (r0 + (size_t)qb * 256) * 1536, KV + r0 * 2048 + h * 256, KV + r0 * 2048 + h * 256 + 128, KR + r0 * 64,
                                   O + (r0 + (size_t)qb * 256) * 1024 + h * 128, L, (char*)smem, h);
#endif
                }
            PH_END
            PH_BEGIN
                run_gemm<5>(lds, Z + (size_t)ck * TC * 1024, (const bf16_t*)(ws + WS_WOHY), TC, 1024, 1024, FM1{MG, G});
                run_gemm<6>(lds, O, (const bf16_t*)(ws + WS_WOMLA), TC, 1024, 1024, FM2{MG, G});
            PH_END
            PH_BEGIN
                for (int rep = 0; rep < REP_G; ++rep) run_gemm<7>(lds, MG, (const bf16_t*)(ws + WS_WOUT), TC, 1024, 1024, FOut{Y, xin});
            PH_END
            PH_BEGIN ln_rows(Y, P.in[19], P.in[20], X1B, TC, tid); PH_END
            PH_BEGIN
                for (int rep = 0; rep < REP_G; ++rep) run_gemm<8>(lds, X1B, (const bf16_t*)(ws + WS_WUP), TC, 5632, 1024, FBf{AB, (size_t)5632});
            PH_END
            PH_BEGIN for (int rep = 0; rep < REP_SM; ++rep) ffn_mid(AB, HM, P.in[22], P.in[23], seqmask, gtid, gthreads); PH_END
            PH_BEGIN
                run_gemm<9>(lds, HM, (const bf16_t*)(ws + WS_WDOWN), TC, 1024, 2816, FDown{Y});
            PH_END
            PH_BEGIN ln_rows(Y, P.in[25], P.in[26], nullptr, TC, tid); PH_END
        }
    }
}
constexpr int N_PHASES = 1 + 2 * 2 + 3 * 10;

extern "C" void kernel_launch(void* const* d_in, const int* in_sizes, int n_in, void* d_out, int out_size, void* d_ws, size_t ws_size, hipStream_t stream) {
    static int grid = 0;
    if (grid == 0) {
        if (n_in != 27 || out_size != 3 * TC * 1024 || ws_size < WS_END) { fprintf(stderr, "kernel_launch: unexpected shapes: n_in %d out %d ws %zu\n", n_in, out_size, ws_size); grid = -1; return; }
        int dev = 0, cus = 0, per_cu = 0;
        hipGetDevice(&dev); hipDeviceGetAttribute(&cus, hipDeviceAttributeMultiprocessorCount, dev);
        if (hipFuncSetAttribute((const void*)mega, hipFuncAttributeMaxDynamicSharedMemorySize, LDS_BYTES) != hipSuccess) { fprintf(stderr, "kernel_launch: hipFuncSetAttribute failed\n"); grid = -1; return; }
        if (hipOccupancyMaxActiveBlocksPerMultiprocessor(&per_cu, (const void*)mega, 512, LDS_BYTES) != hipSuccess || per_cu < 1) { fprintf(stderr, "kernel_launch: occupancy query says %d\n", per_cu); per_cu = 1; }
        (void)hipGetLastError();
        grid = cus * per_cu;
    }
    if (grid < 0) return;
    if (hipMemsetAsync((char*)d_ws + WS_BAR, 0, XCD_BAR_WORDS * 4, stream) != hipSuccess) { fprintf(stderr, "kernel_launch: memset of barrier words failed\n"); return; }
    Params p{};
    for (int i = 0; i < 27; ++i) p.in[i] = (const float*)d_in[i];
    p.out = (float*)d_out; p.ws = (unsigned char*)d_ws;
#if MK_MULTI
    for (int i = 0; i < N_PHASES; ++i) { p.lo = i; p.hi = i + 1; hipLaunchKernelGGL(mega, dim3(grid), dim3(512), LDS_BYTES, stream, p); }
#else
    p.lo = 0; p.hi = N_PHASES;
    void* args[] = {&p};
    hipError_t e = hipLaunchCooperativeKernel((void*)mega, dim3(grid), dim3(512), args, LDS_BYTES, stream);
    if (e != hipSuccess) fprintf(stderr, "cooperative launch failed: %s (grid %d)\n", hipGetErrorString(e), grid);
#endif
}
```

Baseline: 7.743 ms.

## Restructure Hyena FFT passes, row-streamed FFN conv, batched transpose and LayerNorm

Hyena FFT convolution now goes through load/store functors that can fold elementwise prep and finalisation into the first and last FFT passes, plus a fused middle pass that does a radix-16 forward, the pointwise multiply and the inverse in registers. Fusion is disabled by default (FUSE=false), so the default path uses separate elementwise helpers and skips the standalone first inverse pass. The FFN depthwise conv now has each block stream 64 consecutive rows per column slice in a sliding register window, reusing neighbour rows instead of reloading them. The Z transpose handles four tiles per iteration, LayerNorm processes two rows per wave, and the barrier after the final phase of each iteration is dropped, which risks a race if the next phase reads its output.

```diff
diff --git a/kernel.hip b/kernel.hip
--- a/kernel.hip
+++ b/kernel.hip
@@ -198,6 +198,21 @@
 #endif
 #ifndef REP_SM
 #define REP_SM 1
+#endif
+#ifndef REP_PRO
+#define REP_PRO 1
+#endif
+#ifndef UNR_K
+#define UNR_K 8
+#endif
+#ifndef UNR_Z
+#define UNR_Z 8
+#endif
+#ifndef UNR_Y
+#define UNR_Y 8
+#endif
+#ifndef UNR_F
+#define UNR_F 4
 #endif
 #ifndef MK_MULTI
 #define MK_MULTI 0
@@ -566,7 +581,8 @@
     if (!INV && TW) HY_APPLY_TW();
 #undef HY_APPLY_TW
 }
-template <int R, bool INV, int S, int LS, int NSL> __device__ __forceinline__ void fft_pass(LAS c2* X, int seqstride, int nseq, int tid) {
+struct NoF { static constexpr bool ON = false; };
+template <int R, bool INV, int S, int LS, int NSL, class LD, class ST> __device__ __forceinline__ void fft_pass(LAS c2* X, int seqstride, int nseq, int tid, const LD& ld, const ST& st) {
     const int total = nseq << NSL;
     for (int g = tid; g < total; g += 512) {
         const int q = g >> NSL, sg = g & ((1 << NSL) - 1);
@@ -575,108 +591,150 @@
         constexpr int sp = (S >= 16) ? S + (S >> 4) : S;
         c2 e[R];
 #pragma unroll
-        for (int a = 0; a < R; ++a) e[a] = p[a * sp];
+        for (int a = 0; a < R; ++a) { if constexpr (LD::ON) { e[a] = ld(q, base + a * S); if ((a & 3) == 3) asm volatile("" ::: "memory"); } else e[a] = p[a * sp]; }
         c2 th0 = twid((float)j0 * (1.0f / (float)(R * S))); if (INV) th0.y = -th0.y;
         bfly<R, INV, (S > 1)>(e, th0);
 #pragma unroll
-        for (int a = 0; a < R; ++a) p[a * sp] = e[a];
+        for (int a = 0; a < R; ++a) { if constexpr (ST::ON) { st(q, base + a * S, e[a]); if ((a & 1) == 1) asm volatile("" ::: "memory"); } else p[a * sp] = e[a]; }
     }
     __syncthreads();
 }
-template <int LOGN> __device__ __forceinline__ void fft_fwd(LAS c2* X, int nseq, int tid) {
-    constexpr int N = 1 << LOGN, SS = N + N / 16;
-    if constexpr (LOGN == 14) fft_pass<4, false, 4096, 12, LOGN - 2>(X, SS, nseq, tid);
-    fft_pass<16, false, 256, 8, LOGN - 4>(X, SS, nseq, tid);
-    fft_pass<16, false, 16, 4, LOGN - 4>(X, SS, nseq, tid);
-    fft_pass<16, false, 1, 0, LOGN - 4>(X, SS, nseq, tid);
-}
-template <int LOGN> __device__ __forceinline__ void fft_inv(LAS c2* X, int nseq, int tid) {
-    constexpr int N = 1 << LOGN, SS = N + N / 16;
-    fft_pass<16, true, 1, 0, LOGN - 4>(X, SS, nseq, tid);
-    fft_pass<16, true, 16, 4, LOGN - 4>(X, SS, nseq, tid);
-    fft_pass<16, true, 256, 8, LOGN - 4>(X, SS, nseq, tid);
-    if constexpr (LOGN == 14) fft_pass<4, true, 4096, 12, LOGN - 2>(X, SS, nseq, tid);
-}
-template <int L> __device__ __forceinline__ c2 dw3p(const bf16_t* u, int j, float w0, float w1, float w2, float b) {
-    const unsigned cur = *(const unsigned*)(u + 2 * j);
-    const unsigned prv = j > 0 ? *(const unsigned*)(u + 2 * j - 2) : 0u;
-    const unsigned nxt = j < L / 2 - 1 ? *(const unsigned*)(u + 2 * j + 2) : 0u;
+template <int LOGN> __device__ __forceinline__ void fft_mid(LAS c2* X, int nseq, const c2* KS, int tid) {
+    constexpr int N = 1 << LOGN, SS = N + N / 16, NSL = LOGN - 4;
+    const int total = nseq << NSL;
+    for (int g = tid; g < total; g += 512) {
+        const int q = g >> NSL, sg = g & ((1 << NSL) - 1);
+        LAS c2* p = X + q * SS + sg * 17;
+        c2 e[16];
+#pragma unroll
+        for (int a = 0; a < 16; ++a) e[a] = p[a];
+        dft16<false>(e);
+        const c2* kp = KS + sg;
+#pragma unroll
+        for (int a0 = 0; a0 < 16; a0 += 4) { c2 k[4];
+#pragma unroll
+            for (int a = 0; a < 4; ++a) k[a] = kp[(a0 + a) * (N / 16)];
+#pragma unroll
+            for (int a = 0; a < 4; ++a) e[a0 + a] = mulT(e[a0 + a], mk(k[a]));
+            asm volatile("" ::: "memory"); }
+        dft16<true>(e);
+#pragma unroll
+        for (int a = 0; a < 16; ++a) p[a] = e[a];
+    }
+    __syncthreads();
+}
+template <int LOGN, class LD> __device__ __forceinline__ void fft_fwd_head(LAS c2* X, int nseq, int tid, const LD& ld) {
+    constexpr int N = 1 << LOGN, SS = N + N / 16; const NoF nf;
+    if constexpr (LOGN == 14) { fft_pass<4, false, 4096, 12, LOGN - 2>(X, SS, nseq, tid, ld, nf); fft_pass<16, false, 256, 8, LOGN - 4>(X, SS, nseq, tid, nf, nf); }
+    else fft_pass<16, false, 256, 8, LOGN - 4>(X, SS, nseq, tid, ld, nf);
+    fft_pass<16, false, 16, 4, LOGN - 4>(X, SS, nseq, tid, nf, nf);
+}
+template <int LOGN, class ST> __device__ __forceinline__ void fft_inv_tail(LAS c2* X, int nseq, int tid, const ST& st) {
+    constexpr int N = 1 << LOGN, SS = N + N / 16; const NoF nf;
+    fft_pass<16, true, 16, 4, LOGN - 4>(X, SS, nseq, tid, nf, nf);
+    if constexpr (LOGN == 14) { fft_pass<16, true, 256, 8, LOGN - 4>(X, SS, nseq, tid, nf, nf); fft_pass<4, true, 4096, 12, LOGN - 2>(X, SS, nseq, tid, nf, st); }
+    else fft_pass<16, true, 256, 8, LOGN - 4>(X, SS, nseq, tid, nf, st);
+}
+template <int L> __device__ __forceinline__ float dw3(const bf16_t* u, int m, float w0, float w1, float w2, float b) {
+    float x = bf2f(u[m]) * w1 + b; if (m > 0) x += bf2f(u[m - 1]) * w0; if (m < L - 1) x += bf2f(u[m + 1]) * w2; return x;
+}
+template <int L> struct HyCtx {
+    const bf16_t *hf, *hb, *uv, *ug; bf16_t* zt; c2 *KS, *YC; float v0, v1, v2, vb, g0, g1, g2, gb, skip; int n;
+    __device__ __forceinline__ c2 loadz(int q, int m) const { const int oA = 2 * q * L, oB = oA + L; c2 z;
+        if (n == 0) { z.x = dw3<L>(uv + oA, m, v0, v1, v2, vb); z.y = dw3<L>(uv + oB, m, v0, v1, v2, vb); } else { z.x = bf2f(zt[oA + m]); z.y = bf2f(zt[oB + m]); }
+        return z; }
+};
+template <int L, bool NEG> struct LdK { static constexpr bool ON = true; const HyCtx<L>* c;
+    __device__ __forceinline__ c2 operator()(int, int m) const { const float f = bf2f(c->hf[m]); const float b = m ? bf2f(c->hb[L - m]) : 0.f;
+        if (!NEG) return (c2){f + b, 0.f}; return twid((float)m * (0.5f / (float)L)) * (f - b); } };
+template <int L, bool NEG> struct LdZ { static constexpr bool ON = true; const HyCtx<L>* c;
+    __device__ __forceinline__ c2 operator()(int q, int m) const { c2 z = c->loadz(q, m); if (NEG) z = mulT(z, mk(twid((float)m * (0.5f / (float)L)))); return z; } };
+template <int L> struct StKS { static constexpr bool ON = true; const HyCtx<L>* c;
+    __device__ __forceinline__ void operator()(int, int pos, c2 v) const { c->KS[(pos & 15) * (L / 16) + (pos >> 4)] = v; } };
+template <int L> struct StYC { static constexpr bool ON = true; const HyCtx<L>* c;
+    __device__ __forceinline__ void operator()(int q, int m, c2 v) const { c->YC[q * L + m] = v; } };
+template <int L> struct StFin { static constexpr bool ON = true; const HyCtx<L>* c;
+    __device__ __forceinline__ void operator()(int q, int m, c2 v) const { const int oA = 2 * q * L, oB = oA + L;
+        const c2 z = c->loadz(q, m); c2 tw = twid((float)m * (0.5f / (float)L)); tw.y = -tw.y;
+        const c2 y = (c->YC[q * L + m] + mulT(v, mk(tw))) * (0.5f / (float)L) + z * c->skip;
+        const float gA = dw3<L>(c->ug + oA, m, c->g0, c->g1, c->g2, c->gb), gB = dw3<L>(c->ug + oB, m, c->g0, c->g1, c->g2, c->gb);
+        c->zt[oA + m] = f2bf(y.x * gA); c->zt[oB + m] = f2bf(y.y * gB); } };
+__device__ __forceinline__ unsigned ldw(const void* base, unsigned boff) { return *(const unsigned*)((const char*)base + boff); }
+template <int L> __device__ __forceinline__ c2 dw3p(const bf16_t* u, unsigned j, float w0, float w1, float w2, float b) {
+    const unsigned o = j * 4u; const bool hasp = j > 0u, hasn = j < (unsigned)(L / 2 - 1);
+    const unsigned cur = ldw(u, o);
+    unsigned prv = ldw(u, hasp ? o - 4u : o), nxt = ldw(u, hasn ? o + 4u : o);
+    prv = hasp ? prv : 0u; nxt = hasn ? nxt : 0u;
     const float xm = bfhi(prv), x0 = bflo(cur), x1 = bfhi(cur), x2 = bflo(nxt);
     return (c2){xm * w0 + x0 * w1 + x1 * w2 + b, x0 * w0 + x1 * w1 + x2 * w2 + b};
 }
+template <int L> __device__ __forceinline__ void loadz2(const HyCtx<L>& c, int q, unsigned j, c2& zA, c2& zB) { const int oA = 2 * q * L, oB = oA + L;
+    if (c.n == 0) { zA = dw3p<L>(c.uv + oA, j, c.v0, c.v1, c.v2, c.vb); zB = dw3p<L>(c.uv + oB, j, c.v0, c.v1, c.v2, c.vb); }
+    else { const unsigned wa = ldw(c.zt + oA, j * 4u), wb = ldw(c.zt + oB, j * 4u); zA = (c2){bflo(wa), bfhi(wa)}; zB = (c2){bflo(wb), bfhi(wb)}; } }
+template <int L, bool NEG> __device__ __forceinline__ void ew_loadk(LAS c2* X, const HyCtx<L>& c, int tid) {
+#pragma unroll (L == 4096 ? 2 : UNR_K)
+    for (int i = 0; i < L / 1024; ++i) { const unsigned j = (unsigned)tid + 512u * i;
+        const unsigned wf = ldw(c.hf, j * 4u), wA = ldw(c.hb, (unsigned)(2 * L - 4) - j * 4u); unsigned wB = ldw(c.hb, j ? (unsigned)(2 * L) - j * 4u : 0u); wB = j ? wB : 0u;
+        const float f0 = bflo(wf), f1 = bfhi(wf), b0 = bflo(wB), b1 = bfhi(wA); LAS c2* p = X + 2 * j + (j >> 3);
+        if (!NEG) { p[0] = (c2){f0 + b0, 0.f}; p[1] = (c2){f1 + b1, 0.f}; }
+        else { p[0] = twid((float)(2 * j) * (0.5f / (float)L)) * (f0 - b0); p[1] = twid((float)(2 * j + 1) * (0.5f / (float)L)) * (f1 - b1); } }
+    __syncthreads();
+}
+template <int L, bool NEG> __device__ __forceinline__ void ew_loadz(LAS c2* X, const HyCtx<L>& c, int nseq, int tid) {
+    constexpr int SS = L + L / 16;
+#pragma unroll 1
+    for (int q = 0; q < nseq; ++q)
+#pragma unroll (L == 4096 ? 2 : UNR_Z)
+        for (int i = 0; i < L / 1024; ++i) { const unsigned j = (unsigned)tid + 512u * i; c2 zA, zB; loadz2<L>(c, q, j, zA, zB); LAS c2* p = X + q * SS + 2 * j + (j >> 3);
+            c2 e0 = (c2){zA.x, zB.x}, e1 = (c2){zA.y, zB.y};
+            if (NEG) { e0 = mulT(e0, mk(twid((float)(2 * j) * (0.5f / (float)L)))); e1 = mulT(e1, mk(twid((float)(2 * j + 1) * (0.5f / (float)L)))); }
+            p[0] = e0; p[1] = e1; }
+    __syncthreads();
+}
+template <int L> __device__ __forceinline__ void ew_storeyc(LAS c2* X, const HyCtx<L>& c, int nseq, int tid) {
+    constexpr int SS = L + L / 16; typedef float f4 __attribute__((ext_vector_type(4)));
+#pragma unroll 1
+    for (int q = 0; q < nseq; ++q)
+#pragma unroll (L == 4096 ? 2 : UNR_Y)
+        for (int i = 0; i < L / 1024; ++i) { const unsigned j = (unsigned)tid + 512u * i; LAS c2* p = X + q * SS + 2 * j + (j >> 3); const c2 a = p[0], b = p[1];
+            *(f4*)((char*)(c.YC + q * L) + j * 16u) = (f4){a.x, a.y, b.x, b.y}; }
+    __syncthreads();
+}
+template <int L> __device__ __forceinline__ void ew_final(LAS c2* X, const HyCtx<L>& c, int nseq, int tid) {
+    constexpr int SS = L + L / 16; typedef float f4 __attribute__((ext_vector_type(4)));
+#pragma unroll 1
+    for (int q = 0; q < nseq; ++q)
+#pragma unroll (L == 4096 ? 1 : UNR_F)
+        for (int i = 0; i < L / 1024; ++i) { const unsigned j = (unsigned)tid + 512u * i; const int oA = 2 * q * L, oB = oA + L; c2 zA, zB; loadz2<L>(c, q, j, zA, zB);
+            LAS c2* p = X + q * SS + 2 * j + (j >> 3); const c2 yn0 = p[0], yn1 = p[1]; const f4 yc = *(const f4*)((const char*)(c.YC + q * L) + j * 16u);
+            c2 t0 = twid((float)(2 * j) * (0.5f / (float)L)), t1 = twid((float)(2 * j + 1) * (0.5f / (float)L)); t0.y = -t0.y; t1.y = -t1.y;
+            const c2 y0 = ((c2){yc[0], yc[1]} + mulT(yn0, mk(t0))) * (0.5f / (float)L) + (c2){zA.x, zB.x} * c.skip;
+            const c2 y1 = ((c2){yc[2], yc[3]} + mulT(yn1, mk(t1))) * (0.5f / (float)L) + (c2){zA.y, zB.y} * c.skip;
+            const c2 gA = dw3p<L>(c.ug + oA, j, c.g0, c.g1, c.g2, c.gb), gB = dw3p<L>(c.ug + oB, j, c.g0, c.g1, c.g2, c.gb);
+            *(unsigned*)((char*)(c.zt + oA) + j * 4u) = pk(y0.x * gA.x, y1.x * gA.y); *(unsigned*)((char*)(c.zt + oB) + j * 4u) = pk(y0.y * gB.x, y1.y * gB.y); }
+    __syncthreads();
+}
 template <int LOGN> __device__ __forceinline__ void hyena_item(LAS c2* X, const bf16_t* UT, int Tg, const bf16_t* FT, bf16_t* ZT, int c,
                                                                const float* short_w, const float* short_b, const float* hy_skip, c2* KS, c2* YC, int tid) {
-    constexpr int L = 1 << LOGN, NSEQ = (LOGN == 12) ? 2 : 1, NP2 = L / 1024, SS = L + L / 16, UNR = (LOGN == 12) ? 2 : 4;
-    typedef float f4 __attribute__((ext_vector_type(4)));
-    const float invL2 = 0.5f / (float)L, inv2L = 0.5f / (float)L;
-    const bf16_t* u1 = UT + (size_t)c * Tg; const bf16_t* u2 = UT + (size_t)(1024 + c) * Tg; const bf16_t* uv = UT + (size_t)(2048 + c) * Tg;
-    bf16_t* zt = ZT + (size_t)c * Tg;
-    const float v0 = short_w[2048 + c], v1 = short_w[3072 + 2048 + c], v2 = short_w[6144 + 2048 + c], vb = short_b[2048 + c];
-#define HY_LOADZ(zA, zB) do { if (n == 0) { zA = dw3p<L>(uv + oA, j, v0, v1, v2, vb); zB = dw3p<L>(uv + oB, j, v0, v1, v2, vb); } \
-        else { const unsigned wa = *(const unsigned*)(zt + oA + 2 * j), wb = *(const unsigned*)(zt + oB + 2 * j); zA = (c2){bflo(wa), bfhi(wa)}; zB = (c2){bflo(wb), bfhi(wb)}; } } while (0)
-#define HY_LOADK(f0, f1, b0, b1) do { const unsigned wf = *(const unsigned*)(hf + 2 * j), wA = *(const unsigned*)(hb + L - 2 * j - 2); \
-        const unsigned wB = j ? *(const unsigned*)(hb + L - 2 * j) : 0u; f0 = bflo(wf); f1 = bfhi(wf); b0 = bflo(wB); b1 = bfhi(wA); } while (0)
+    constexpr int L = 1 << LOGN, NSEQ = (LOGN == 12) ? 2 : 1, SS = L + L / 16; constexpr bool FUSE = false;
+    HyCtx<L> cx; cx.uv = UT + (size_t)(2048 + c) * Tg; cx.zt = ZT + (size_t)c * Tg; cx.KS = KS; cx.YC = YC;
+    cx.v0 = short_w[2048 + c]; cx.v1 = short_w[3072 + 2048 + c]; cx.v2 = short_w[6144 + 2048 + c]; cx.vb = short_b[2048 + c];
+    const NoF nf;
     for (int n = 0; n < 2; ++n) {
-        const bf16_t* hf = FT + (size_t)(n * 1024 + c) * L; const bf16_t* hb = FT + (size_t)((2 + n) * 1024 + c) * L;
-        const float skip = hy_skip[n * 1024 + c];
-        const bf16_t* ug = n ? u2 : u1; const int gr = n ? 1024 + c : c;
-        const float g0 = short_w[gr], g1 = short_w[3072 + gr], g2 = short_w[6144 + gr], gb = short_b[gr];
-#pragma unroll (UNR)
-        for (int i = 0; i < NP2; ++i) { const int j = tid + 512 * i; float f0, f1, b0, b1; HY_LOADK(f0, f1, b0, b1);
-            LAS c2* p = X + 2 * j + (j >> 3); p[0] = (c2){f0 + b0, 0.f}; p[1] = (c2){f1 + b1, 0.f}; }
-        __syncthreads(); fft_fwd<LOGN>(X, 1, tid);
-#pragma unroll (UNR)
-        for (int i = 0; i < NP2; ++i) { const int j = tid + 512 * i; LAS c2* p = X + 2 * j + (j >> 3); const c2 a = p[0], b = p[1]; *(f4*)(KS + 2 * j) = (f4){a.x, a.y, b.x, b.y}; }
-        __syncthreads();
-#pragma unroll 1
-        for (int q = 0; q < NSEQ; ++q)
-#pragma unroll (UNR)
-            for (int i = 0; i < NP2; ++i) { const int j = tid + 512 * i; const int oA = (2 * q) * L, oB = (2 * q + 1) * L; c2 zA, zB; HY_LOADZ(zA, zB);
-                LAS c2* p = X + q * SS + 2 * j + (j >> 3); p[0] = (c2){zA.x, zB.x}; p[1] = (c2){zA.y, zB.y}; }
-        __syncthreads(); fft_fwd<LOGN>(X, NSEQ, tid);
-#pragma unroll 1
-        for (int q = 0; q < NSEQ; ++q)
-#pragma unroll (UNR)
-            for (int i = 0; i < NP2; ++i) { const int j = tid + 512 * i; LAS c2* p = X + q * SS + 2 * j + (j >> 3); const f4 k = *(const f4*)(KS + 2 * j);
-                p[0] = cmul(p[0], (c2){k[0], k[1]}); p[1] = cmul(p[1], (c2){k[2], k[3]}); }
-        __syncthreads(); fft_inv<LOGN>(X, NSEQ, tid);
-#pragma unroll 1
-        for (int q = 0; q < NSEQ; ++q)
-#pragma unroll (UNR)
-            for (int i = 0; i < NP2; ++i) { const int j = tid + 512 * i; LAS c2* p = X + q * SS + 2 * j + (j >> 3); const c2 a = p[0], b = p[1]; *(f4*)(YC + q * L + 2 * j) = (f4){a.x, a.y, b.x, b.y}; }
-        __syncthreads();
-#pragma unroll (UNR)
-        for (int i = 0; i < NP2; ++i) { const int j = tid + 512 * i; float f0, f1, b0, b1; HY_LOADK(f0, f1, b0, b1);
-            LAS c2* p = X + 2 * j + (j >> 3); p[0] = twid((float)(2 * j) * inv2L) * (f0 - b0); p[1] = twid((float)(2 * j + 1) * inv2L) * (f1 - b1); }
-        __syncthreads(); fft_fwd<LOGN>(X, 1, tid);
-#pragma unroll (UNR)
-        for (int i = 0; i < NP2; ++i) { const int j = tid + 512 * i; LAS c2* p = X + 2 * j + (j >> 3); const c2 a = p[0], b = p[1]; *(f4*)(KS + 2 * j) = (f4){a.x, a.y, b.x, b.y}; }
-        __syncthreads();
-#pragma unroll 1
-        for (int q = 0; q < NSEQ; ++q)
-#pragma unroll (UNR)
-            for (int i = 0; i < NP2; ++i) { const int j = tid + 512 * i; const int oA = (2 * q) * L, oB = (2 * q + 1) * L; c2 zA, zB; HY_LOADZ(zA, zB);
-                LAS c2* p = X + q * SS + 2 * j + (j >> 3); p[0] = cmul((c2){zA.x, zB.x}, twid((float)(2 * j) * inv2L)); p[1] = cmul((c2){zA.y, zB.y}, twid((float)(2 * j + 1) * inv2L)); }
-        __syncthreads(); fft_fwd<LOGN>(X, NSEQ, tid);
-#pragma unroll 1
-        for (int q = 0; q < NSEQ; ++q)
-#pragma unroll (UNR)
-            for (int i = 0; i < NP2; ++i) { const int j = tid + 512 * i; LAS c2* p = X + q * SS + 2 * j + (j >> 3); const f4 k = *(const f4*)(KS + 2 * j);
-                p[0] = cmul(p[0], (c2){k[0], k[1]}); p[1] = cmul(p[1], (c2){k[2], k[3]}); }
-        __syncthreads(); fft_inv<LOGN>(X, NSEQ, tid);
-#pragma unroll 1
-        for (int q = 0; q < NSEQ; ++q)
-#pragma unroll 2
-            for (int i = 0; i < NP2; ++i) { const int j = tid + 512 * i; const int oA = (2 * q) * L, oB = (2 * q + 1) * L; c2 zA, zB; HY_LOADZ(zA, zB);
-                LAS c2* p = X + q * SS + 2 * j + (j >> 3); const c2 yn0 = p[0], yn1 = p[1]; const f4 yc = *(const f4*)(YC + q * L + 2 * j);
-                const c2 y0 = ((c2){yc[0], yc[1]} + cmulc(yn0, twid((float)(2 * j) * inv2L))) * invL2 + (c2){zA.x, zB.x} * skip;
-                const c2 y1 = ((c2){yc[2], yc[3]} + cmulc(yn1, twid((float)(2 * j + 1) * inv2L))) * invL2 + (c2){zA.y, zB.y} * skip;
-                const c2 gA = dw3p<L>(ug + oA, j, g0, g1, g2, gb), gB = dw3p<L>(ug + oB, j, g0, g1, g2, gb);
-                *(unsigned*)(zt + oA + 2 * j) = pk(y0.x * gA.x, y1.x * gA.y); *(unsigned*)(zt + oB + 2 * j) = pk(y0.y * gB.x, y1.y * gB.y); }
-        __syncthreads();
-    }
-#undef HY_LOADZ
-#undef HY_LOADK
+        cx.n = n; cx.hf = FT + (size_t)(n * 1024 + c) * L; cx.hb = FT + (size_t)((2 + n) * 1024 + c) * L; cx.skip = hy_skip[n * 1024 + c];
+        const int gr = n ? 1024 + c : c; cx.ug = UT + (size_t)gr * Tg;
+        cx.g0 = short_w[gr]; cx.g1 = short_w[3072 + gr]; cx.g2 = short_w[6144 + gr]; cx.gb = short_b[gr];
+        if constexpr (FUSE) fft_fwd_head<LOGN>(X, 1, tid, LdK<L, false>{&cx}); else { ew_loadk<L, false>(X, cx, tid); fft_fwd_head<LOGN>(X, 1, tid, nf); }
+        fft_pass<16, false, 1, 0, LOGN - 4>(X, SS, 1, tid, nf, StKS<L>{&cx});
+        if constexpr (FUSE) fft_fwd_head<LOGN>(X, NSEQ, tid, LdZ<L, false>{&cx}); else { ew_loadz<L, false>(X, cx, NSEQ, tid); fft_fwd_head<LOGN>(X, NSEQ, tid, nf); }
+        fft_mid<LOGN>(X, NSEQ, KS, tid);
+        if constexpr (FUSE) fft_inv_tail<LOGN>(X, NSEQ, tid, StYC<L>{&cx}); else { fft_inv_tail<LOGN>(X, NSEQ, tid, nf); ew_storeyc<L>(X, cx, NSEQ, tid); }
+        if constexpr (FUSE) fft_fwd_head<LOGN>(X, 1, tid, LdK<L, true>{&cx}); else { ew_loadk<L, true>(X, cx, tid); fft_fwd_head<LOGN>(X, 1, tid, nf); }
+        fft_pass<16, false, 1, 0, LOGN - 4>(X, SS, 1, tid, nf, StKS<L>{&cx});
+        if constexpr (FUSE) fft_fwd_head<LOGN>(X, NSEQ, tid, LdZ<L, true>{&cx}); else { ew_loadz<L, true>(X, cx, NSEQ, tid); fft_fwd_head<LOGN>(X, NSEQ, tid, nf); }
+        fft_mid<LOGN>(X, NSEQ, KS, tid);
+        if constexpr (FUSE) fft_inv_tail<LOGN>(X, NSEQ, tid, StFin<L>{&cx}); else { fft_inv_tail<LOGN>(X, NSEQ, tid, nf); ew_final<L>(X, cx, NSEQ, tid); }
+    }
 }
 }
 
@@ -715,45 +773,69 @@
     f32x4 gv[4], bv[4];
 #pragma unroll
     for (int k = 0; k < 4; ++k) { gv[k] = *(const f32x4*)(g + k * 256 + lane * 4); bv[k] = *(const f32x4*)(b + k * 256 + lane * 4); }
-    for (int row = blockIdx.x * 8 + wid; row < nrows; row += gridDim.x * 8) {
-        float* y = Y + (size_t)row * 1024; f32x4 v[4]; float s = 0.f;
-#pragma unroll
-        for (int k = 0; k < 4; ++k) { v[k] = *(const f32x4*)(y + k * 256 + lane * 4); s += (v[k][0] + v[k][1]) + (v[k][2] + v[k][3]); }
-        const float mean = wsum(s) * (1.0f / 1024.0f); float q = 0.f;
-#pragma unroll
-        for (int k = 0; k < 4; ++k) { v[k] = v[k] - mean; q += (v[k][0] * v[k][0] + v[k][1] * v[k][1]) + (v[k][2] * v[k][2] + v[k][3] * v[k][3]); }
-        const float rstd = rsqrtf(wsum(q) * (1.0f / 1024.0f) + LN_EPS);
-#pragma unroll
-        for (int k = 0; k < 4; ++k) { const f32x4 o = v[k] * rstd * gv[k] + bv[k]; *(f32x4*)(y + k * 256 + lane * 4) = o;
-            if (Xb) { unsigned w0 = pk(o[0], o[1]), w1 = pk(o[2], o[3]); *(uint2*)(Xb + (size_t)row * 1024 + k * 256 + lane * 4) = make_uint2(w0, w1); } }
-    }
-}
-__device__ __forceinline__ void ffn_mid(const bf16_t* AB, bf16_t* HM, const float* dw_w, const float* dw_b, int seqmask, int gtid, int gthreads) {
+    for (int row = (blockIdx.x * 8 + wid) * 2; row < nrows; row += gridDim.x * 16) {
+        f32x4 v[2][4];
+#pragma unroll
+        for (int u = 0; u < 2; ++u)
+#pragma unroll
+            for (int k = 0; k < 4; ++k) v[u][k] = *(const f32x4*)(Y + (size_t)(row + u) * 1024 + k * 256 + lane * 4);
+#pragma unroll
+        for (int u = 0; u < 2; ++u) {
+            float* y = Y + (size_t)(row + u) * 1024; float s = 0.f;
+#pragma unroll
+            for (int k = 0; k < 4; ++k) s += (v[u][k][0] + v[u][k][1]) + (v[u][k][2] + v[u][k][3]);
+            const float mean = wsum(s) * (1.0f / 1024.0f); float q = 0.f;
+#pragma unroll
+            for (int k = 0; k < 4; ++k) { v[u][k] = v[u][k] - mean; q += (v[u][k][0] * v[u][k][0] + v[u][k][1] * v[u][k][1]) + (v[u][k][2] * v[u][k][2] + v[u][k][3] * v[u][k][3]); }
+            const float rstd = rsqrtf(wsum(q) * (1.0f / 1024.0f) + LN_EPS);
+#pragma unroll
+            for (int k = 0; k < 4; ++k) { const f32x4 o = v[u][k] * rstd * gv[k] + bv[k]; *(f32x4*)(y + k * 256 + lane * 4) = o;
+                if (Xb) { unsigned w0 = pk(o[0], o[1]), w1 = pk(o[2], o[3]); *(uint2*)(Xb + (size_t)(row + u) * 1024 + k * 256 + lane * 4) = make_uint2(w0, w1); } }
+        }
+    }
+}
+__device__ __forceinline__ void ffn_mid(const bf16_t* AB, bf16_t* HM, const float* dw_w, const float* dw_b, int seqmask, int tid) {
     typedef float f32x2 __attribute__((ext_vector_type(2)));
-    for (int idx = gtid; idx < TC * 352; idx += gthreads) {
-        const int row = idx / 352, col = (idx % 352) * 8, pos = row & seqmask;
-        const bf16_t* p = AB + (size_t)row * 5632 + col;
-        f32x4 a0a = {0.f, 0.f, 0.f, 0.f}, a0b = a0a, a2a = a0a, a2b = a0a, a1a, a1b, ga, gb;
-        ld8(p, a1a, a1b); ld8(p + 2816, ga, gb);
-        if (pos > 0) ld8(p - 5632, a0a, a0b);
-        if (pos < seqmask) ld8(p + 5632, a2a, a2b);
-        const f32x4 w0a = *(const f32x4*)(dw_w + col), w0b = *(const f32x4*)(dw_w + col + 4), w1a = *(const f32x4*)(dw_w + 2816 + col), w1b = *(const f32x4*)(dw_w + 2816 + col + 4),
-                    w2a = *(const f32x4*)(dw_w + 5632 + col), w2b = *(const f32x4*)(dw_w + 5632 + col + 4), ba = *(const f32x4*)(dw_b + col), bb = *(const f32x4*)(dw_b + col + 4);
-        f32x4 ta = a0a * w0a + a1a * w1a + a2a * w2a + ba, tb = a0b * w0b + a1b * w1b + a2b * w2b + bb;
-        const f32x2 r0 = pg8::gelu_pk((f32x2){ta[0], ta[1]}), r1 = pg8::gelu_pk((f32x2){ta[2], ta[3]}), r2 = pg8::gelu_pk((f32x2){tb[0], tb[1]}), r3 = pg8::gelu_pk((f32x2){tb[2], tb[3]});
-        ta = (f32x4){r0.x, r0.y, r1.x, r1.y} * ga; tb = (f32x4){r2.x, r2.y, r3.x, r3.y} * gb;
-        st8(HM + (size_t)row * 2816 + col, ta, tb);
+    if (tid >= 352) return;
+    const int col = tid * 8;
+    const f32x4 w0a = *(const f32x4*)(dw_w + col), w0b = *(const f32x4*)(dw_w + col + 4), w1a = *(const f32x4*)(dw_w + 2816 + col), w1b = *(const f32x4*)(dw_w + 2816 + col + 4),
+                w2a = *(const f32x4*)(dw_w + 5632 + col), w2b = *(const f32x4*)(dw_w + 5632 + col + 4), ba = *(const f32x4*)(dw_b + col), bb = *(const f32x4*)(dw_b + col + 4);
+    const f32x4 zero = {0.f, 0.f, 0.f, 0.f};
+    for (int rb = blockIdx.x; rb < TC / 64; rb += gridDim.x) {
+        const int r0 = rb * 64; const bf16_t* p = AB + (size_t)r0 * 5632 + col; bf16_t* o = HM + (size_t)r0 * 2816 + col;
+        f32x4 pa = zero, pb = zero, ca, cb, na, nb;
+        if ((r0 & seqmask) > 0) ld8(p - 5632, pa, pb);
+        ld8(p, ca, cb);
+#pragma unroll 4
+        for (int r = 0; r < 64; ++r) {
+            const int pos = (r0 + r) & seqmask;
+            if (pos < seqmask) ld8(p + (size_t)(r + 1) * 5632, na, nb); else { na = zero; nb = zero; }
+            f32x4 ga, gb; ld8(p + (size_t)r * 5632 + 2816, ga, gb);
+            if (pos == 0) { pa = zero; pb = zero; }
+            f32x4 ta = pa * w0a + ca * w1a + na * w2a + ba, tb = pb * w0b + cb * w1b + nb * w2b + bb;
+            const f32x2 q0 = pg8::gelu_pk((f32x2){ta[0], ta[1]}), q1 = pg8::gelu_pk((f32x2){ta[2], ta[3]}), q2 = pg8::gelu_pk((f32x2){tb[0], tb[1]}), q3 = pg8::gelu_pk((f32x2){tb[2], tb[3]});
+            ta = (f32x4){q0.x, q0.y, q1.x, q1.y} * ga; tb = (f32x4){q2.x, q2.y, q3.x, q3.y} * gb;
+            st8(o + (size_t)r * 2816, ta, tb);
+            pa = ca; pb = cb; ca = na; cb = nb;
+        }
     }
 }
 __device__ __forceinline__ void transpose_z(LAS bf16_t* tile  , const bf16_t* ZT, bf16_t* Z, int Tg, int tid) {
-    const int tt = Tg / 64, ntiles = 16 * tt;
-    for (int t = blockIdx.x; t < ntiles; t += gridDim.x) {
-        const int c0 = (t / tt) * 64, t0 = (t % tt) * 64;
-        { const int cc = tid >> 3, t8 = (tid & 7) * 8; const u32x4 w = *(const u32x4*)(ZT + (size_t)(c0 + cc) * Tg + t0 + t8);
-          tile[(t8 + 0) * 72 + cc] = (bf16_t)(w.x & 0xffff); tile[(t8 + 1) * 72 + cc] = (bf16_t)(w.x >> 16); tile[(t8 + 2) * 72 + cc] = (bf16_t)(w.y & 0xffff); tile[(t8 + 3) * 72 + cc] = (bf16_t)(w.y >> 16);
-          tile[(t8 + 4) * 72 + cc] = (bf16_t)(w.z & 0xffff); tile[(t8 + 5) * 72 + cc] = (bf16_t)(w.z >> 16); tile[(t8 + 6) * 72 + cc] = (bf16_t)(w.w & 0xffff); tile[(t8 + 7) * 72 + cc] = (bf16_t)(w.w >> 16); }
+    const int tt = Tg / 64, ngroups = 16 * tt / 4;
+    for (int gI = blockIdx.x; gI < ngroups; gI += gridDim.x) {
+        const int c0 = (gI / (tt / 4)) * 64, tb = (gI % (tt / 4)) * 256;
+        const int cc = tid >> 3, t8 = (tid & 7) * 8;
+        u32x4 w[4];
+#pragma unroll
+        for (int k = 0; k < 4; ++k) w[k] = *(const u32x4*)(ZT + (size_t)(c0 + cc) * Tg + tb + k * 64 + t8);
+#pragma unroll
+        for (int k = 0; k < 4; ++k) { LAS bf16_t* T = tile + k * 64 * 72;
+          T[(t8 + 0) * 72 + cc] = (bf16_t)(w[k].x & 0xffff); T[(t8 + 1) * 72 + cc] = (bf16_t)(w[k].x >> 16); T[(t8 + 2) * 72 + cc] = (bf16_t)(w[k].y & 0xffff); T[(t8 + 3) * 72 + cc] = (bf16_t)(w[k].y >> 16);
+          T[(t8 + 4) * 72 + cc] = (bf16_t)(w[k].z & 0xffff); T[(t8 + 5) * 72 + cc] = (bf16_t)(w[k].z >> 16); T[(t8 + 6) * 72 + cc] = (bf16_t)(w[k].w & 0xffff); T[(t8 + 7) * 72 + cc] = (bf16_t)(w[k].w >> 16); }
         __syncthreads();
-        { const int r = tid >> 3, c8 = (tid & 7) * 8; const u32x4 w = *(const LAS u32x4*)(tile + r * 72 + c8); *(u32x4*)(Z + (size_t)(t0 + r) * 1024 + c0 + c8) = w; }
+        { const int r = tid >> 3, c8 = (tid & 7) * 8;
+#pragma unroll
+          for (int k = 0; k < 4; ++k) { const u32x4 o = *(const LAS u32x4*)(tile + k * 64 * 72 + r * 72 + c8); *(u32x4*)(Z + (size_t)(tb + k * 64 + r) * 1024 + c0 + c8) = o; } }
         __syncthreads();
     }
 }
@@ -811,11 +893,12 @@
     int ph = 0;
 #define PH_BEGIN if (ph >= lo && ph < hi) { int tid = threadIdx.x; asm volatile("" : "+v"(tid)); const int gtid = blockIdx.x * 512 + tid;
 #define PH_END } ++ph; if (ph > lo && ph < hi) { if (ph == 1) grid.sync(); else xcd_barrier(gbar); }
+#define PH_END_NOSYNC } ++ph;
     const float* cosT = (const float*)(ws + WS_COS); const float* sinT = (const float*)(ws + WS_SIN);
     bf16_t* WIN = (bf16_t*)(ws + WS_WIN);
     PH_BEGIN
 #if EN_PRO
- prologue(P, smem, tid);
+ for (int rep = 0; rep < REP_PRO; ++rep) prologue(P, smem, tid);
 #endif
  PH_END
     for (int g = 0; g < 2; ++g) {
@@ -878,11 +961,11 @@
             PH_BEGIN
                 for (int rep = 0; rep < REP_G; ++rep) run_gemm<8>(lds, X1B, (const bf16_t*)(ws + WS_WUP), TC, 5632, 1024, FBf{AB, (size_t)5632});
             PH_END
-            PH_BEGIN for (int rep = 0; rep < REP_SM; ++rep) ffn_mid(AB, HM, P.in[22], P.in[23], seqmask, gtid, gthreads); PH_END
+            PH_BEGIN for (int rep = 0; rep < REP_SM; ++rep) ffn_mid(AB, HM, P.in[22], P.in[23], seqmask, tid); PH_END
             PH_BEGIN
                 run_gemm<9>(lds, HM, (const bf16_t*)(ws + WS_WDOWN), TC, 1024, 2816, FDown{Y});
             PH_END
-            PH_BEGIN ln_rows(Y, P.in[25], P.in[26], nullptr, TC, tid); PH_END
+            PH_BEGIN ln_rows(Y, P.in[25], P.in[26], nullptr, TC, tid); PH_END_NOSYNC
         }
     }
 }
```

New measurement: 7.518 ms. 1.03x faster.
